# Kernel tuning notes

Measured on AMD Instinct MI355X. Metric: run time of the kernel, lower is better.

The kernel has to match this reference:

```python
"""One hybrid decoder layer: pre-RMSNorm -> parallel token mixers (dilated sliding-window attention with a
mixture of dilations, and sliding-window GQA with attention sinks) fed by ONE combined input projection ->
per-branch projection to D_MODEL -> per-channel sigmoid-gated merge -> ONE output projection -> residual;
then pre-RMSNorm -> squared-ReLU MLP -> residual.

Inputs:  x (BATCH, SEQ, D_MODEL) float32, positions (BATCH, SEQ) int32, per-layer weights with leading DEPTH axis.
Output:  (BATCH, SEQ, D_MODEL) float32.
"""
import jax, jax.numpy as jnp
from jax import lax
import numpy as np

D_MODEL = 1024
BATCH = 8
SEQ = 4096
DEPTH = 1

HEAD_DIM = 64
DIL_PAIRS = ((128, 1), (512, 4), (2048, 16))
DIL_HEADS_PER_GROUP = 4
DIL_HEADS = DIL_HEADS_PER_GROUP * len(DIL_PAIRS)
DIL_WIDTH = DIL_HEADS * HEAD_DIM
DIL_OUT_WIDTH = DIL_HEADS_PER_GROUP * HEAD_DIM
SWA_WINDOW = 128
SWA_Q_HEADS = 8
SWA_KV_HEADS = 2
SWA_Q_WIDTH = SWA_Q_HEADS * HEAD_DIM
SWA_KV_WIDTH = SWA_KV_HEADS * HEAD_DIM
ROPE_THETA = 500000.0
ROPE_DIM = HEAD_DIM // 4
D_FF = 4 * D_MODEL
BLOCK = 128
EPS = 1e-6
NEG = -1e30
IN_SIZES = (DIL_WIDTH, DIL_WIDTH, DIL_WIDTH, SWA_Q_WIDTH, SWA_KV_WIDTH, SWA_KV_WIDTH, D_MODEL, D_MODEL)
IN_WIDTH = sum(IN_SIZES)


def rmsnorm(x, g):
    xf = x.astype(jnp.float32)
    y = xf * lax.rsqrt(jnp.mean(xf * xf, axis=-1, keepdims=True) + EPS)
    return (y * g.astype(jnp.float32)).astype(x.dtype)


def rope_tables(positions):
    inv_freq = ROPE_THETA ** (-jnp.arange(0, ROPE_DIM, 2, dtype=jnp.float32) / ROPE_DIM)
    ang = positions.astype(jnp.float32)[..., None] * inv_freq
    return jnp.cos(ang)[:, :, None, :], jnp.sin(ang)[:, :, None, :]


def apply_partial_rope(x, cos, sin):
    half = ROPE_DIM // 2
    xr = x[..., :ROPE_DIM].astype(jnp.float32)
    x1, x2 = xr[..., :half], xr[..., half:]
    rot = jnp.concatenate([x1 * cos - x2 * sin, x2 * cos + x1 * sin], axis=-1).astype(x.dtype)
    return jnp.concatenate([rot, x[..., ROPE_DIM:]], axis=-1)


def banded_attention(q, k, v, max_dist, sinks=None):
    """Causal banded attention over N independent sequences.
    q: (B, N, L, H, Dh); k, v: (B, N, L, Hkv, Dh). Query i sees keys j with 0 <= i - j <= max_dist (max_dist <= BLOCK).
    Optional per-head sink logits (H,) join the softmax denominator only.
    Returns out (B, N, L, H, Dh) and log-denominator lse (B, N, L, H)."""
    B, N, L, H, Dh = q.shape
    Hkv = k.shape[3]
    G = H // Hkv
    Lp = -(-L // BLOCK) * BLOCK
    pad = Lp - L
    if pad:
        cfg = ((0, 0), (0, 0), (0, pad), (0, 0), (0, 0))
        q, k, v = jnp.pad(q, cfg), jnp.pad(k, cfg), jnp.pad(v, cfg)
    nb = Lp // BLOCK
    qb = q.reshape(B, N, nb, BLOCK, Hkv, G, Dh).astype(jnp.float32)

    def band(t):
        tp = jnp.pad(t, ((0, 0), (0, 0), (BLOCK, 0), (0, 0), (0, 0)))
        tb = tp.reshape(B, N, nb + 1, BLOCK, Hkv, Dh)
        return jnp.concatenate([tb[:, :, :-1], tb[:, :, 1:]], axis=3)

    kb = band(k).astype(jnp.float32)
    vb = band(v).astype(jnp.float32)
    scale = 1.0 / np.sqrt(Dh).astype(np.float32)
    s = jnp.einsum('bnjqhgd,bnjkhd->bnjhgqk', qb, kb) * scale
    blk = jnp.arange(nb)[:, None, None]
    qpos = blk * BLOCK + jnp.arange(BLOCK)[None, :, None]
    kpos = (blk - 1) * BLOCK + jnp.arange(2 * BLOCK)[None, None, :]
    dist = qpos - kpos
    mask = (dist >= 0) & (dist <= max_dist) & (kpos >= 0)
    s = jnp.where(mask[:, None, None, :, :], s, jnp.float32(NEG))
    m = jnp.max(s, axis=-1, keepdims=True)
    if sinks is not None:
        sk = sinks.astype(jnp.float32).reshape(Hkv, G)[:, :, None, None]
        m = jnp.maximum(m, sk)
        p = jnp.exp(s - m)
        denom = jnp.sum(p, axis=-1, keepdims=True) + jnp.exp(sk - m)
    else:
        p = jnp.exp(s - m)
        denom = jnp.sum(p, axis=-1, keepdims=True)
    o = jnp.einsum('bnjhgqk,bnjkhd->bnjqhgd', p / denom, vb)
    o = o.reshape(B, N, Lp, H, Dh)[:, :, :L].astype(v.dtype)
    lse = (m + jnp.log(denom))[..., 0]
    lse = lse.transpose(0, 1, 2, 5, 3, 4).reshape(B, N, Lp, H)[:, :, :L]
    return o, lse


def dilated_attention(q, k, v):
    """LongNet-style mixture of dilations, causal. q, k, v: (B, S, DIL_HEADS, Dh).
    Head group g with (w, d): query t attends to t, t-d, ..., t-w (keys gathered by stride d, i.e. a
    sliding window of w/d+1 keys over the d-strided subsequence containing t). Head slot j of the
    three groups is combined with weights softmax_g(log denominator)."""
    B, S, _, Dh = q.shape
    outs, lses = [], []
    for g, (w, d) in enumerate(DIL_PAIRS):
        lo, hi = g * DIL_HEADS_PER_GROUP, (g + 1) * DIL_HEADS_PER_GROUP

        def strided(t):
            return t[:, :, lo:hi].reshape(B, S // d, d, DIL_HEADS_PER_GROUP, Dh).transpose(0, 2, 1, 3, 4)

        o, lse = banded_attention(strided(q), strided(k), strided(v), w // d)
        outs.append(o.transpose(0, 2, 1, 3, 4).reshape(B, S, DIL_HEADS_PER_GROUP, Dh))
        lses.append(lse.transpose(0, 2, 1, 3).reshape(B, S, DIL_HEADS_PER_GROUP))
    alpha = jax.nn.softmax(jnp.stack(lses, axis=0), axis=0)
    o = jnp.sum(alpha[..., None] * jnp.stack(outs, axis=0).astype(jnp.float32), axis=0)
    return o.reshape(B, S, DIL_OUT_WIDTH).astype(q.dtype)


def setup_inputs(seed: int = 0) -> dict:
    key = jax.random.key(seed)
    ks = jax.random.split(key, 16)
    f32 = jnp.float32

    def w(k, shape, fan_in):
        return jax.random.normal(k, shape, f32) * (fan_in ** -0.5)

    def gain(k, shape):
        return 1.0 + 0.02 * jax.random.normal(k, shape, f32)

    x = jax.random.normal(ks[0], (BATCH, SEQ, D_MODEL), f32)
    offset = jax.random.randint(ks[1], (BATCH, 1), 0, 1024, dtype=jnp.int32)
    positions = (offset + jnp.arange(SEQ, dtype=jnp.int32)[None, :]).astype(jnp.int32)
    return {
        "x": x,
        "positions": positions,
        "ln1_g": gain(ks[2], (DEPTH, D_MODEL)),
        "w_in": w(ks[3], (DEPTH, D_MODEL, IN_WIDTH), D_MODEL),
        "q_norm_a": gain(ks[4], (DEPTH, HEAD_DIM)),
        "k_norm_a": gain(ks[5], (DEPTH, HEAD_DIM)),
        "q_norm_b": gain(ks[6], (DEPTH, HEAD_DIM)),
        "k_norm_b": gain(ks[7], (DEPTH, HEAD_DIM)),
        "sinks": 0.5 * jax.random.normal(ks[8], (DEPTH, SWA_Q_HEADS), f32),
        "w_branch_a": w(ks[9], (DEPTH, DIL_OUT_WIDTH, D_MODEL), DIL_OUT_WIDTH),
        "w_branch_b": w(ks[10], (DEPTH, SWA_Q_WIDTH, D_MODEL), SWA_Q_WIDTH),
        "w_out": w(ks[11], (DEPTH, D_MODEL, D_MODEL), D_MODEL),
        "ln2_g": gain(ks[12], (DEPTH, D_MODEL)),
        "w_up": w(ks[13], (DEPTH, D_MODEL, D_FF), D_MODEL),
        "w_down": w(ks[14], (DEPTH, D_FF, D_MODEL), D_FF),
    }


def reference(x, positions, ln1_g, w_in, q_norm_a, k_norm_a, q_norm_b, k_norm_b, sinks,
              w_branch_a, w_branch_b, w_out, ln2_g, w_up, w_down):
    B, S, _ = x.shape
    cos, sin = rope_tables(positions)
    offsets = np.cumsum(np.array(IN_SIZES))[:-1].tolist()
    for l in range(DEPTH):
        h = rmsnorm(x, ln1_g[l])
        proj = h @ w_in[l]
        qa, ka, va, qb, kb, vb, ga, gb = jnp.split(proj, offsets, axis=-1)
        qa = apply_partial_rope(rmsnorm(qa.reshape(B, S, DIL_HEADS, HEAD_DIM), q_norm_a[l]), cos, sin)
        ka = apply_partial_rope(rmsnorm(ka.reshape(B, S, DIL_HEADS, HEAD_DIM), k_norm_a[l]), cos, sin)
        va = va.reshape(B, S, DIL_HEADS, HEAD_DIM)
        oa = dilated_attention(qa, ka, va)
        qb = apply_partial_rope(rmsnorm(qb.reshape(B, S, SWA_Q_HEADS, HEAD_DIM), q_norm_b[l]), cos, sin)
        kb = apply_partial_rope(rmsnorm(kb.reshape(B, S, SWA_KV_HEADS, HEAD_DIM), k_norm_b[l]), cos, sin)
        vb = vb.reshape(B, S, SWA_KV_HEADS, HEAD_DIM)
        ob, _ = banded_attention(qb[:, None], kb[:, None], vb[:, None], SWA_WINDOW - 1, sinks[l])
        ob = ob.reshape(B, S, SWA_Q_WIDTH)
        mix = jax.nn.sigmoid(ga) * (oa @ w_branch_a[l]) + jax.nn.sigmoid(gb) * (ob @ w_branch_b[l])
        x = x + mix @ w_out[l]
        h2 = rmsnorm(x, ln2_g[l])
        x = x + jnp.square(jax.nn.relu(h2 @ w_up[l])) @ w_down[l]
    return x
```

## Files before the change

kernel.hip:

```cpp
#include <hip/hip_runtime.h>
#include <cstdio>
#include <cstdint>
namespace pg8 {
#define PG8_LAS __attribute__((address_space(3)))
typedef unsigned short bf16_t;
typedef short bf16x8 __attribute__((ext_vector_type(8)));
typedef float f32x4 __attribute__((ext_vector_type(4)));
typedef unsigned u32x4 __attribute__((ext_vector_type(4)));
constexpr int BM = 256, BK = 64, HALF = 128, HTB = HALF * BK * 2  , STAGE_BYTES = 8 * HTB, NXCD = 8, WGM = 8;

__host__ __device__ __forceinline__ int lds_byte(int r, int c) { const int st = (r >> 4) * 2 + (c >> 5), rr = r & 15, cc = c & 31, ob = rr * 64 + cc * 2; return st * 1024 + (ob ^ (((ob >> 9) & 1) << 5)); }
__host__ __device__ __forceinline__ void stage_rc(int b, int& R, int& C) { const int st = b / 1024, sb = b % 1024, swz = sb ^ (((sb >> 9) & 1) << 5); R = (st >> 1) * 16 + swz / 64; C = (st & 1) * 32 + (swz % 64) / 2; }
__host__ __device__ __forceinline__ int perm32(int rho) { const int n = rho >> 4, i = rho & 15; return 8 * (i >> 2) + 4 * n + (i & 3); }

struct Unit { int pm, pn; };
struct Gemm { const bf16_t* A; const bf16_t* Bt; int M, N, K; };

struct StaticOrder {
    int nM, nN, nwg, G, c;
    __host__ __device__ void init(int M, int N, int G_, int c_) { nM = M / BM; nN = N / BM; nwg = nM * nN; G = G_; c = c_; }
    __host__ __device__ bool next(int i, Unit& u) const {
        const long L = (long)i * G + c; if (L >= nwg) return false;
        int wgid = (int)L; { const int q = nwg / NXCD, r = nwg % NXCD, xcd = wgid % NXCD, off = wgid / NXCD; wgid = (xcd < r ? xcd * (q + 1) : r * (q + 1) + (xcd - r) * q) + off; }
        const int nig = WGM * nN, gid = wgid / nig, fm = gid * WGM, gsz = (nM - fm) < WGM ? (nM - fm) : WGM;
        u.pm = fm + ((wgid % nig) % gsz); u.pn = (wgid % nig) / gsz; return true;
    }
    __device__ __forceinline__ void a_ready(const Unit&) const {}
    __device__ __forceinline__ void done(const Unit&) const {}
};
__device__ __forceinline__ unsigned cvt_pk_bf16(float lo, float hi) { unsigned r; asm volatile("v_cvt_pk_bf16_f32 %0, %1, %2" : "=v"(r) : "v"(lo), "v"(hi)); return r; }
typedef unsigned u32x2 __attribute__((ext_vector_type(2)));
constexpr float C2 = 0.125f * 1.4426950408889634f;
__device__ __forceinline__ float sigmoid_f(float v) { return __builtin_amdgcn_rcpf(1.0f + __builtin_amdgcn_exp2f(-1.4426950408889634f * v)); }
__device__ __forceinline__ f32x4 bf2_to_f4(unsigned a, unsigned b) { f32x4 r; r[0] = __uint_as_float(a << 16); r[1] = __uint_as_float(a & 0xffff0000u); r[2] = __uint_as_float(b << 16); r[3] = __uint_as_float(b & 0xffff0000u); return r; }

struct EpiInProj {
    static constexpr bool PERM = true, AFTER_DRAIN = false;
    bf16_t *QA, *KA, *VA, *QB, *KB, *VB, *GA, *GB; const float* cs; const float *qna, *kna, *qnb, *knb;
    __device__ __forceinline__ void operator()(const f32x4 (&acc)[2][2][4][2], const Unit& u, int wr, int wc, int fr, int fq) const {
        const int pn = u.pn;
        bf16_t* base; int pitch, col, mode; const float* gain = qna; float scale = 1.f;
        if (pn < 3)        { base = QA; pitch = 768; col = (pn * 4 + wc) * 64; mode = 1; gain = qna; scale = C2; }
        else if (pn < 6)   { base = KA; pitch = 768; col = ((pn - 3) * 4 + wc) * 64; mode = 1; gain = kna; }
        else if (pn < 9)   { base = VA; pitch = 768; col = ((pn - 6) * 4 + wc) * 64; mode = 0; }
        else if (pn < 11)  { base = QB; pitch = 512; col = ((pn - 9) * 4 + wc) * 64; mode = 1; gain = qnb; scale = C2; }
        else if (pn == 11) { if (wc < 2) { base = KB; pitch = 128; col = wc * 64; mode = 1; gain = knb; } else { base = VB; pitch = 128; col = (wc - 2) * 64; mode = 0; } }
        else if (pn < 16)  { base = GA; pitch = 1024; col = (pn - 12) * 256 + wc * 64; mode = 2; }
        else               { base = GB; pitch = 1024; col = (pn - 16) * 256 + wc * 64; mode = 2; }
        const int row0 = u.pm * BM + wr * 64 + fr;
        if (mode == 1) {
            f32x4 g[2][2];
#pragma unroll
            for (int bj = 0; bj < 2; ++bj)
#pragma unroll
                for (int n = 0; n < 2; ++n) g[bj][n] = *(const f32x4*)(gain + 32 * bj + 8 * fq + 4 * n) * scale;
#pragma unroll
            for (int ai = 0; ai < 2; ++ai)
#pragma unroll
                for (int m = 0; m < 4; ++m) {
                    const int row = row0 + ai * HALF + m * 16;
                    const float* csr = cs + (size_t)row * 16;
                    const f32x4 c0 = *(const f32x4*)(csr), c1 = *(const f32x4*)(csr + 4), s0 = *(const f32x4*)(csr + 8), s1 = *(const f32x4*)(csr + 12);
                    float ss = 0.f;
#pragma unroll
                    for (int bj = 0; bj < 2; ++bj)
#pragma unroll
                        for (int n = 0; n < 2; ++n) { const f32x4 v = acc[ai][bj][m][n]; ss += (v[0] * v[0] + v[1] * v[1]) + (v[2] * v[2] + v[3] * v[3]); }
                    ss += __shfl_xor(ss, 16); ss += __shfl_xor(ss, 32);
                    const float rinv = rsqrtf(ss * (1.0f / 64.0f) + 1e-6f);
                    f32x4 y[2][2];
#pragma unroll
                    for (int bj = 0; bj < 2; ++bj)
#pragma unroll
                        for (int n = 0; n < 2; ++n) y[bj][n] = acc[ai][bj][m][n] * rinv * g[bj][n];
                    f32x4 p0, p1;
#pragma unroll
                    for (int i = 0; i < 4; ++i) { p0[i] = __shfl_xor(y[0][0][i], 16); p1[i] = __shfl_xor(y[0][1][i], 16); }
                    if (fq == 0) { y[0][0] = y[0][0] * c0 - p0 * s0; y[0][1] = y[0][1] * c1 - p1 * s1; }
                    else if (fq == 1) { y[0][0] = y[0][0] * c0 + p0 * s0; y[0][1] = y[0][1] * c1 + p1 * s1; }
                    bf16_t* rowp = base + (size_t)row * pitch + col + 8 * fq;
#pragma unroll
                    for (int bj = 0; bj < 2; ++bj) { u32x4 w; w.x = cvt_pk_bf16(y[bj][0][0], y[bj][0][1]); w.y = cvt_pk_bf16(y[bj][0][2], y[bj][0][3]); w.z = cvt_pk_bf16(y[bj][1][0], y[bj][1][1]); w.w = cvt_pk_bf16(y[bj][1][2], y[bj][1][3]);
                        *(u32x4*)(rowp + 32 * bj) = w; }
                }
        } else {
#pragma unroll
            for (int ai = 0; ai < 2; ++ai)
#pragma unroll
                for (int m = 0; m < 4; ++m) {
                    const int row = row0 + ai * HALF + m * 16;
                    bf16_t* rowp = base + (size_t)row * pitch + col + 8 * fq;
#pragma unroll
                    for (int bj = 0; bj < 2; ++bj) { f32x4 v0 = acc[ai][bj][m][0], v1 = acc[ai][bj][m][1];
                        if (mode == 2) {
#pragma unroll
                            for (int i = 0; i < 4; ++i) { v0[i] = sigmoid_f(v0[i]); v1[i] = sigmoid_f(v1[i]); } }
                        u32x4 w; w.x = cvt_pk_bf16(v0[0], v0[1]); w.y = cvt_pk_bf16(v0[2], v0[3]); w.z = cvt_pk_bf16(v1[0], v1[1]); w.w = cvt_pk_bf16(v1[2], v1[3]);
                        *(u32x4*)(rowp + 32 * bj) = w; }
                }
        }
    }
};
struct EpiMergeA {
    static constexpr bool PERM = true, AFTER_DRAIN = false;
    const bf16_t* G; float* T;
    __device__ __forceinline__ void operator()(const f32x4 (&acc)[2][2][4][2], const Unit& u, int wr, int wc, int fr, int fq) const {
        const int row0 = u.pm * BM + wr * 64 + fr, col0 = u.pn * BM + wc * 32 + 8 * fq;
#pragma unroll
        for (int ai = 0; ai < 2; ++ai)
#pragma unroll
            for (int m = 0; m < 4; ++m) { const size_t off = (size_t)(row0 + ai * HALF + m * 16) * 1024 + col0;
#pragma unroll
                for (int bj = 0; bj < 2; ++bj) { const u32x4 gw = *(const u32x4*)(G + off + bj * HALF);
                    *(f32x4*)(T + off + bj * HALF) = acc[ai][bj][m][0] * bf2_to_f4(gw.x, gw.y);
                    *(f32x4*)(T + off + bj * HALF + 4) = acc[ai][bj][m][1] * bf2_to_f4(gw.z, gw.w); } }
    }
};
struct EpiMergeB {
    static constexpr bool PERM = true, AFTER_DRAIN = false;
    const bf16_t* G; const float* T; bf16_t* MIX;
    __device__ __forceinline__ void operator()(const f32x4 (&acc)[2][2][4][2], const Unit& u, int wr, int wc, int fr, int fq) const {
        const int row0 = u.pm * BM + wr * 64 + fr, col0 = u.pn * BM + wc * 32 + 8 * fq;
#pragma unroll
        for (int ai = 0; ai < 2; ++ai)
#pragma unroll
            for (int m = 0; m < 4; ++m) { const size_t off = (size_t)(row0 + ai * HALF + m * 16) * 1024 + col0;
#pragma unroll
                for (int bj = 0; bj < 2; ++bj) { const u32x4 gw = *(const u32x4*)(G + off + bj * HALF);
                    const f32x4 t0 = *(const f32x4*)(T + off + bj * HALF), t1 = *(const f32x4*)(T + off + bj * HALF + 4);
                    const f32x4 v0 = t0 + acc[ai][bj][m][0] * bf2_to_f4(gw.x, gw.y), v1 = t1 + acc[ai][bj][m][1] * bf2_to_f4(gw.z, gw.w);
                    u32x4 w; w.x = cvt_pk_bf16(v0[0], v0[1]); w.y = cvt_pk_bf16(v0[2], v0[3]); w.z = cvt_pk_bf16(v1[0], v1[1]); w.w = cvt_pk_bf16(v1[2], v1[3]);
                    *(u32x4*)(MIX + off + bj * HALF) = w; } }
    }
};
struct EpiOutProj {
    static constexpr bool PERM = false, AFTER_DRAIN = false;
    const float* X; float* OUT; bf16_t* XN; float* SS;
    __device__ __forceinline__ void operator()(const f32x4 (&acc)[2][2][4][2], const Unit& u, int wr, int wc, int fr, int fq) const {
        const int row0 = u.pm * BM + wr * 64 + fr, col0 = u.pn * BM + wc * 32 + 4 * fq;
#pragma unroll
        for (int ai = 0; ai < 2; ++ai)
#pragma unroll
            for (int m = 0; m < 4; ++m) { const int row = row0 + ai * HALF + m * 16; const size_t off = (size_t)row * 1024 + col0; float ss = 0.f;
#pragma unroll
                for (int bj = 0; bj < 2; ++bj)
#pragma unroll
                    for (int n = 0; n < 2; ++n) { const f32x4 v = *(const f32x4*)(X + off + bj * HALF + n * 16) + acc[ai][bj][m][n];
                        *(f32x4*)(OUT + off + bj * HALF + n * 16) = v; ss += (v[0] * v[0] + v[1] * v[1]) + (v[2] * v[2] + v[3] * v[3]);
                        u32x2 w; w.x = cvt_pk_bf16(v[0], v[1]); w.y = cvt_pk_bf16(v[2], v[3]); *(u32x2*)(XN + off + bj * HALF + n * 16) = w; }
                ss += __shfl_xor(ss, 16); ss += __shfl_xor(ss, 32);
                if (fq == 0) SS[(size_t)row * 16 + u.pn * 4 + wc] = ss; }
    }
};
struct EpiUp {
    static constexpr bool PERM = true, AFTER_DRAIN = false;
    const float* SS; bf16_t* H;
    __device__ __forceinline__ void operator()(const f32x4 (&acc)[2][2][4][2], const Unit& u, int wr, int wc, int fr, int fq) const {
        const int row0 = u.pm * BM + wr * 64 + fr, col0 = u.pn * BM + wc * 32 + 8 * fq;
#pragma unroll
        for (int ai = 0; ai < 2; ++ai)
#pragma unroll
            for (int m = 0; m < 4; ++m) { const int row = row0 + ai * HALF + m * 16;
                const f32x4 a = *(const f32x4*)(SS + (size_t)row * 16), b = *(const f32x4*)(SS + (size_t)row * 16 + 4), c = *(const f32x4*)(SS + (size_t)row * 16 + 8), d = *(const f32x4*)(SS + (size_t)row * 16 + 12);
                const f32x4 s4 = (a + b) + (c + d); const float r = rsqrtf(((s4[0] + s4[1]) + (s4[2] + s4[3])) * (1.0f / 1024.0f) + 1e-6f);
                bf16_t* rowp = H + (size_t)row * 4096 + col0;
#pragma unroll
                for (int bj = 0; bj < 2; ++bj) { f32x4 v0 = acc[ai][bj][m][0] * r, v1 = acc[ai][bj][m][1] * r;
#pragma unroll
                    for (int i = 0; i < 4; ++i) { v0[i] = fmaxf(v0[i], 0.f); v0[i] *= v0[i]; v1[i] = fmaxf(v1[i], 0.f); v1[i] *= v1[i]; }
                    u32x4 w; w.x = cvt_pk_bf16(v0[0], v0[1]); w.y = cvt_pk_bf16(v0[2], v0[3]); w.z = cvt_pk_bf16(v1[0], v1[1]); w.w = cvt_pk_bf16(v1[2], v1[3]);
                    *(u32x4*)(rowp + bj * HALF) = w; } }
    }
};
struct EpiDown {
    static constexpr bool PERM = false, AFTER_DRAIN = false;
    float* OUT;
    __device__ __forceinline__ void operator()(const f32x4 (&acc)[2][2][4][2], const Unit& u, int wr, int wc, int fr, int fq) const {
        const int row0 = u.pm * BM + wr * 64 + fr, col0 = u.pn * BM + wc * 32 + 4 * fq;
#pragma unroll
        for (int ai = 0; ai < 2; ++ai)
#pragma unroll
            for (int m = 0; m < 4; ++m) { float* rowp = OUT + (size_t)(row0 + ai * HALF + m * 16) * 1024 + col0;
#pragma unroll
                for (int bj = 0; bj < 2; ++bj)
#pragma unroll
                    for (int n = 0; n < 2; ++n) { f32x4* p = (f32x4*)(rowp + bj * HALF + n * 16); *p = *p + acc[ai][bj][m][n]; } }
    }
};
template <class Epi, class Sched, bool ALIGN_EPI = false, bool SP2 = false>
__device__ __forceinline__ void gemm_phase(PG8_LAS unsigned char* lds, const Gemm g, const Sched& S, const Epi& E, const int wave_in  ) {
    int tid_; asm volatile("v_mbcnt_lo_u32_b32 %0, -1, 0\n\tv_mbcnt_hi_u32_b32 %0, -1, %0" : "=v"(tid_)); tid_ += wave_in * 64;
    const int tid = tid_, wid = wave_in, lane = tid & 63, wr = wid >> 2, wc = wid & 3, fr = lane & 15, fq = lane >> 4;
    const int K = g.K, nt = K / BK;
    unsigned voffA[2], voffB[2];
#pragma unroll
    for (int i = 0; i < 2; ++i) { int R, C; stage_rc(tid * 16 + i * 8192, R, C); const int Rb = Epi::PERM ? ((R & ~31) + perm32(R & 31)) : R;
        voffA[i] = (unsigned)(R * K + C) * 2u; voffB[i] = (unsigned)(Rb * K + C) * 2u; }
    const size_t kstep = (size_t)(BK * 2);
    const size_t hstep = (size_t)HALF * K * 2;
    const size_t tstep = 2 * hstep;
    const unsigned ldsw = (unsigned)wid * 1024u;
    const int aoff = lds_byte(wr * 64 + fr, fq * 8), boff = lds_byte(wc * 32 + fr, fq * 8);
#define PG8_SA(b, h) (((b) * 2 + (h)) * HTB)
#define PG8_SB(b, h) ((4 + (b) * 2 + (h)) * HTB)
#define PG8_STAGE(bufoff, gbase, voff) do { _Pragma("unroll") for (int _i = 0; _i < 2; ++_i) \
        __builtin_amdgcn_global_load_lds((const unsigned*)((const char*)(gbase) + (voff)[_i]), (PG8_LAS unsigned*)(lds + (bufoff) + ldsw + _i * 8192), 16, 0, 0); } while (0)
#define PG8_LDA(dst, b, h) do { _Pragma("unroll") for (int m = 0; m < 4; ++m) _Pragma("unroll") for (int k = 0; k < 2; ++k) dst[m][k] = *(const PG8_LAS bf16x8*)(lds + PG8_SA(b, h) + aoff + m * 2048 + k * 1024); } while (0)
#define PG8_LDB(dst, b, h) do { _Pragma("unroll") for (int n = 0; n < 2; ++n) _Pragma("unroll") for (int k = 0; k < 2; ++k) dst[n][k] = *(const PG8_LAS bf16x8*)(lds + PG8_SB(b, h) + boff + n * 2048 + k * 1024); } while (0)
#define PG8_MMA(ai, bj, At, Bt) do { __builtin_amdgcn_s_setprio(1); _Pragma("unroll") for (int m = 0; m < 4; ++m) _Pragma("unroll") for (int n = 0; n < 2; ++n) _Pragma("unroll") for (int k = 0; k < 2; ++k) \
        acc[ai][bj][m][n] = __builtin_amdgcn_mfma_f32_16x16x32_bf16(Bt[n][k], At[m][k], acc[ai][bj][m][n], 0, 0, 0); __builtin_amdgcn_s_setprio(0); } while (0)
#define PG8_WAIT_V(n) asm volatile("s_waitcnt vmcnt(" #n ")" ::: "memory")
#define PG8_WAIT_L(n) asm volatile("s_waitcnt lgkmcnt(" #n ")" ::: "memory")
#define PG8_BAR __builtin_amdgcn_s_barrier()
#define PG8_SCHED __builtin_amdgcn_sched_barrier(0)
    Unit cur, nxt; int ui = 0;
    if (!S.next(0, cur)) return;
    f32x4 acc[2][2][4][2];
#pragma unroll
    for (int a = 0; a < 2; ++a)
#pragma unroll
        for (int b = 0; b < 2; ++b)
#pragma unroll
            for (int m = 0; m < 4; ++m)
#pragma unroll
                for (int n = 0; n < 2; ++n) acc[a][b][m][n] = (f32x4){0.f, 0.f, 0.f, 0.f};
    bf16x8 At[4][2], B0[2][2], B1[2][2];
    const char* cA = (const char*)g.A + (size_t)cur.pm * tstep; const char* cB = (const char*)g.Bt + (size_t)cur.pn * tstep;
    S.a_ready(cur);
    if constexpr (SP2) {
        PG8_STAGE(PG8_SB(0, 0), cB, voffB); PG8_STAGE(PG8_SB(0, 1), cB + hstep, voffB); PG8_STAGE(PG8_SA(0, 0), cA, voffA); PG8_STAGE(PG8_SA(0, 1), cA + hstep, voffA);
        if (wr == 1) PG8_BAR;
        PG8_WAIT_V(2); PG8_BAR;
        PG8_STAGE(PG8_SB(1, 0), cB + kstep, voffB); PG8_STAGE(PG8_SA(1, 0), cA + kstep, voffA); PG8_STAGE(PG8_SB(1, 1), cB + hstep + kstep, voffB);
        PG8_WAIT_V(6); PG8_BAR;
    } else {
        PG8_STAGE(PG8_SB(0, 0), cB, voffB); PG8_STAGE(PG8_SA(0, 0), cA, voffA); PG8_STAGE(PG8_SB(0, 1), cB + hstep, voffB); PG8_STAGE(PG8_SA(0, 1), cA + hstep, voffA);
        if (wr == 1) PG8_BAR;
        PG8_WAIT_V(4); PG8_BAR;
        PG8_STAGE(PG8_SB(1, 0), cB + kstep, voffB); PG8_STAGE(PG8_SA(1, 0), cA + kstep, voffA); PG8_STAGE(PG8_SB(1, 1), cB + hstep + kstep, voffB);
        PG8_WAIT_V(6); PG8_BAR;
    }
    for (;;) {
        const bool has_next = S.next(ui + 1, nxt);
        const char* nA = has_next ? (const char*)g.A + (size_t)nxt.pm * tstep : cA; const char* nB = has_next ? (const char*)g.Bt + (size_t)nxt.pn * tstep : cB;
        for (int t = 0; t < nt; t += 2) {
            const bool last = (t == nt - 2);
            const char* a1 = cA + (size_t)(t + 1) * kstep;
            const char* a2 = last ? nA : cA + (size_t)(t + 2) * kstep; const char* b2 = last ? nB : cB + (size_t)(t + 2) * kstep;
            const char* a3 = a2 + kstep; const char* b3 = b2 + kstep;
            if (last && has_next) S.a_ready(nxt);
            if constexpr (SP2) {
            PG8_LDB(B0, 0, 0); PG8_LDB(B1, 0, 1); PG8_SCHED; PG8_LDA(At, 0, 0); PG8_STAGE(PG8_SA(1, 1), a1 + hstep, voffA);
            PG8_WAIT_V(8); PG8_WAIT_L(0); PG8_BAR; PG8_MMA(0, 0, At, B0); PG8_MMA(0, 1, At, B1); PG8_BAR; PG8_SCHED;
            PG8_LDA(At, 0, 1); PG8_STAGE(PG8_SB(0, 0), b2, voffB); PG8_STAGE(PG8_SB(0, 1), b2 + hstep, voffB); PG8_STAGE(PG8_SA(0, 0), a2, voffA);
            PG8_WAIT_V(8); PG8_WAIT_L(0); PG8_BAR; PG8_MMA(1, 0, At, B0); PG8_MMA(1, 1, At, B1); PG8_BAR; PG8_SCHED;
            PG8_LDB(B0, 1, 0); PG8_LDB(B1, 1, 1); PG8_SCHED; PG8_LDA(At, 1, 0); PG8_STAGE(PG8_SA(0, 1), a2 + hstep, voffA);
            PG8_WAIT_V(8); PG8_WAIT_L(0); PG8_BAR; PG8_MMA(0, 0, At, B0); PG8_MMA(0, 1, At, B1); PG8_BAR; PG8_SCHED;
            PG8_LDA(At, 1, 1); PG8_STAGE(PG8_SB(1, 0), b3, voffB); PG8_STAGE(PG8_SB(1, 1), b3 + hstep, voffB); PG8_STAGE(PG8_SA(1, 0), a3, voffA);
            PG8_WAIT_V(8); PG8_WAIT_L(0); PG8_BAR; PG8_MMA(1, 0, At, B0); PG8_MMA(1, 1, At, B1); PG8_BAR; PG8_SCHED;
            } else {
            PG8_LDB(B0, 0, 0); PG8_SCHED; PG8_LDA(At, 0, 0); PG8_STAGE(PG8_SA(1, 1), a1 + hstep, voffA);
            PG8_WAIT_L(8); PG8_BAR; PG8_WAIT_L(0); PG8_MMA(0, 0, At, B0); PG8_BAR; PG8_SCHED;
            PG8_LDB(B1, 0, 1); PG8_STAGE(PG8_SB(0, 0), b2, voffB);
            PG8_BAR; PG8_WAIT_L(0); PG8_MMA(0, 1, At, B1); PG8_BAR;
            PG8_LDA(At, 0, 1); PG8_STAGE(PG8_SA(0, 0), a2, voffA);
            PG8_BAR; PG8_WAIT_L(0); PG8_MMA(1, 0, At, B0); PG8_BAR; PG8_SCHED;
            PG8_STAGE(PG8_SB(0, 1), b2 + hstep, voffB);
            PG8_WAIT_V(6); PG8_BAR; PG8_MMA(1, 1, At, B1); PG8_BAR;
            PG8_LDB(B0, 1, 0); PG8_SCHED; PG8_LDA(At, 1, 0); PG8_STAGE(PG8_SA(0, 1), a2 + hstep, voffA);
            PG8_WAIT_L(8); PG8_BAR; PG8_WAIT_L(0); PG8_MMA(0, 0, At, B0); PG8_BAR; PG8_SCHED;
            PG8_LDB(B1, 1, 1); PG8_STAGE(PG8_SB(1, 0), b3, voffB);
            PG8_BAR; PG8_WAIT_L(0); PG8_MMA(0, 1, At, B1); PG8_BAR;
            PG8_LDA(At, 1, 1); PG8_STAGE(PG8_SA(1, 0), a3, voffA);
            PG8_BAR; PG8_WAIT_L(0); PG8_MMA(1, 0, At, B0); PG8_BAR; PG8_SCHED;
            PG8_STAGE(PG8_SB(1, 1), b3 + hstep, voffB);
            PG8_WAIT_V(6); PG8_BAR; PG8_MMA(1, 1, At, B1); PG8_BAR;
            }
        }
        if constexpr (ALIGN_EPI) { if (wr == 0) PG8_BAR; }
        if constexpr (!Epi::AFTER_DRAIN) { E(acc, cur, wr, wc, fr, fq); S.done(cur); }
        if (!has_next) break;
#pragma unroll
        for (int a = 0; a < 2; ++a)
#pragma unroll
            for (int b = 0; b < 2; ++b)
#pragma unroll
                for (int m = 0; m < 4; ++m)
#pragma unroll
                    for (int n = 0; n < 2; ++n) acc[a][b][m][n] = (f32x4){0.f, 0.f, 0.f, 0.f};
        cur = nxt; cA = nA; cB = nB; ++ui;
        if constexpr (ALIGN_EPI) { if (wr == 1) PG8_BAR; }
    }
    PG8_WAIT_V(0);
    if constexpr (!ALIGN_EPI) { if (wr == 0) PG8_BAR; }
    PG8_BAR;
    if constexpr (Epi::AFTER_DRAIN) { E.fused(acc, cur, wr, wc, fr, fq, lds, wid, lane); S.done(cur); }
#undef PG8_SA
#undef PG8_SB
#undef PG8_STAGE
#undef PG8_LDA
#undef PG8_LDB
#undef PG8_MMA
#undef PG8_WAIT_V
#undef PG8_WAIT_L
#undef PG8_BAR
#undef PG8_SCHED
}
}
#define GAS __attribute__((address_space(1)))
#define LAS __attribute__((address_space(3)))
typedef unsigned short bf16;
typedef unsigned v4u __attribute__((ext_vector_type(4)));
typedef unsigned v2u __attribute__((ext_vector_type(2)));
typedef float f32x4 __attribute__((ext_vector_type(4)));
typedef float f32x16 __attribute__((ext_vector_type(16)));
typedef short bf16x8 __attribute__((ext_vector_type(8)));
typedef short s16x4 __attribute__((ext_vector_type(4)));
typedef GAS unsigned gu32;
#define RLX_AGENT __ATOMIC_RELAXED, __HIP_MEMORY_SCOPE_AGENT
#define LDS_WAIT() asm volatile("s_waitcnt lgkmcnt(0)" ::: "memory")
#define VM_WAIT() asm volatile("s_waitcnt vmcnt(0)" ::: "memory")
__device__ __forceinline__ unsigned f2bf(float f) { unsigned u = __builtin_bit_cast(unsigned, f); return (u + 0x7fffu + ((u >> 16) & 1u)) >> 16; }
__device__ __forceinline__ unsigned pk2(float lo, float hi) { return f2bf(lo) | (f2bf(hi) << 16); }
__device__ __forceinline__ int mk_lane_() { int l; asm volatile("v_mbcnt_lo_u32_b32 %0, -1, 0\n\tv_mbcnt_hi_u32_b32 %0, -1, %0" : "=v"(l)); return l; }
#define MK_LANE() mk_lane_()
#define XB_TMO      128
#define XB_XCNT(j)  (256  + 64 * (j))
#define XB_XSUB(j)  (1280 + 64 * (j))
#define XB_XGEN(j)  (2304 + 64 * (j))
#define XB_TOP      3328
#define XB_TOPGEN   3392
#define XCD_BAR_WORDS 3456
#define XB_SPIN_CAP (1u << 18)

__device__ __forceinline__ unsigned xb_ld(unsigned* p)              { return __hip_atomic_load(p, __ATOMIC_RELAXED, __HIP_MEMORY_SCOPE_AGENT); }
__device__ __forceinline__ unsigned xb_add(unsigned* p, unsigned v) { return __hip_atomic_fetch_add(p, v, __ATOMIC_RELAXED, __HIP_MEMORY_SCOPE_AGENT); }
__device__ __forceinline__ unsigned xb_xcc_id() { return (unsigned)__builtin_amdgcn_s_getreg((3 << 11) | 20) & 0xFu; }
#define XB_SPIN(cond, bar) do { unsigned _sp = 0; while (cond) { __builtin_amdgcn_s_sleep(1); \
    if ((++_sp & 255u) == 0u) { if (xb_ld(&(bar)[XB_TMO])) break; if (_sp > XB_SPIN_CAP) { atomicAdd(&(bar)[XB_TMO], 1u); break; } } } } while (0)

struct XcdBarrier {
    unsigned* bar; unsigned x; int wave;
    volatile LAS unsigned* st;
};

__device__ __forceinline__ XcdBarrier xcd_barrier_post(unsigned* bar, volatile LAS unsigned* st, int wave) {
    XcdBarrier b; b.bar = bar; b.x = xb_xcc_id(); b.st = st; b.wave = wave;
    if (wave == 0 && MK_LANE() == 0) (void)xb_add(&bar[XB_XCNT(b.x)], 1u);
    return b;
}
__device__ __forceinline__ void xcd_barrier_complete(unsigned* bar, unsigned x, unsigned& nloc, unsigned& nx) {
    const unsigned G = gridDim.x * gridDim.y * gridDim.z;
    unsigned sum, cnt, mine, sp = 0u;
    for (;;) {
        sum = 0u; cnt = 0u; mine = 0u;
#pragma unroll
        for (unsigned j = 0; j < 16; ++j) { const unsigned c = xb_ld(&bar[XB_XCNT(j)]); sum += c; cnt += (c > 0u) ? 1u : 0u; mine = (j == x) ? c : mine; }
        if (sum == G) break;
        __builtin_amdgcn_s_sleep(1);
        if ((++sp & 255u) == 0u) { if (xb_ld(&bar[XB_TMO])) break; if (sp > XB_SPIN_CAP) { atomicAdd(&bar[XB_TMO], 1u); break; } }
    }
    nloc = mine > 0u ? mine : 1u; nx = cnt > 0u ? cnt : 1u;
}

__device__ __forceinline__ void xcd_barrier(const XcdBarrier& b) {
    asm volatile("s_waitcnt vmcnt(0)" ::: "memory");
    __syncthreads();
    if (b.wave == 0 && MK_LANE() == 0) {
        unsigned* bar = b.bar;
        __builtin_amdgcn_s_waitcnt(0);
        unsigned nloc = b.st[0], nx = b.st[1];
        if (nloc == 0u) { xcd_barrier_complete(bar, b.x, nloc, nx); b.st[0] = nloc; b.st[1] = nx; }
        const unsigned old = xb_add(&bar[XB_XSUB(b.x)], 1u);
        const unsigned gen = old / nloc;
        if (old + 1u == (gen + 1u) * nloc) {
            __builtin_amdgcn_fence(__ATOMIC_RELEASE, "agent");
            asm volatile("s_waitcnt vmcnt(0)" ::: "memory");
            const unsigned og = xb_add(&bar[XB_TOP], 1u);
            const unsigned tg = og / nx;
            if (og + 1u == (tg + 1u) * nx) xb_add(&bar[XB_TOPGEN], 1u);
            else XB_SPIN(xb_ld(&bar[XB_TOPGEN]) == tg, bar);
            __builtin_amdgcn_fence(__ATOMIC_ACQUIRE, "agent");
            xb_add(&bar[XB_XGEN(b.x)], 1u);
            asm volatile("s_waitcnt vmcnt(0)" ::: "memory");
        } else {
            XB_SPIN(xb_ld(&bar[XB_XGEN(b.x)]) == gen, bar);
            __builtin_amdgcn_fence(__ATOMIC_ACQUIRE, "agent");
            asm volatile("s_waitcnt vmcnt(0)" ::: "memory");
        }
    }
    __syncthreads();
}
constexpr int NWAVES = 8;
constexpr int BATCH = 8, SEQ = 4096, DM = 1024, FF = 4096, INW = 5120;
constexpr int M = BATCH * SEQ;
constexpr size_t MiB = 1u << 20;
constexpr size_t WS_CTL = 0, CTL_ZERO_BYTES = 64 * 1024;
constexpr size_t WS_WIN = 2 * MiB, WS_WA = 12 * MiB, WS_WB = 13 * MiB, WS_WO = 14 * MiB, WS_W1 = 16 * MiB, WS_W2 = 24 * MiB;
constexpr size_t WS_CS = 32 * MiB, WS_SS = 34 * MiB, WS_LSE = 36 * MiB;
constexpr size_t WS_XN = 40 * MiB;
constexpr size_t WS_QA = 104 * MiB, WS_KA = 152 * MiB, WS_VA = 200 * MiB, WS_QB = 248 * MiB, WS_KB = 280 * MiB, WS_VB = 288 * MiB;
constexpr size_t WS_GA = 296 * MiB, WS_GB = 360 * MiB, WS_OA = 424 * MiB, WS_MIX = 440 * MiB, WS_END = 504 * MiB;
constexpr size_t WS_H = 104 * MiB;
static_assert(WS_H + (size_t)M * FF * 2 <= WS_GB, "hidden overlay");
constexpr int CW_BAR = 1024;
constexpr int RING_OFF = 0, RING_BYTES = 131072, LDSCTL_OFF = RING_BYTES, MISC_OFF = LDSCTL_OFF + 320, LDS_BYTES = 147456;

struct Args { const float* in[15]; float* out; unsigned char* ws; };

__device__ __forceinline__ float wave_sum(float v) {
#pragma unroll
    for (int o = 1; o < 64; o <<= 1) v += __shfl_xor(v, o);
    return v;
}
__device__ __forceinline__ void p0_transpose_item(const float* W, int K, int N, bf16* WT, bool permute, const float* kscale, LAS float* scr, int item, int lane) {
    const int nblk = N / 32, kb = item / nblk, nb = item % nblk, k0 = 64 * kb, n0 = 32 * nb;
#pragma unroll 8
    for (int i = 0; i < 32; ++i) { const int kk = 2 * i + (lane >> 5); float v = W[(size_t)(k0 + kk) * N + n0 + (lane & 31)]; if (kscale) v *= kscale[k0 + kk]; scr[kk * 33 + (lane & 31)] = v; }
    LDS_WAIT(); asm volatile("" ::: "memory");
    const int c = lane & 7;
    const int p0 = permute ? ((n0 & ~255) + 128 * ((n0 >> 5) & 1) + 32 * ((n0 >> 6) & 3)) : n0;
#pragma unroll
    for (int j = 0; j < 4; ++j) { const int n = (lane >> 3) + 8 * j; const LAS float* s = scr + (8 * c) * 33 + n;
        v4u o; o.x = pk2(s[0 * 33], s[1 * 33]); o.y = pk2(s[2 * 33], s[3 * 33]); o.z = pk2(s[4 * 33], s[5 * 33]); o.w = pk2(s[6 * 33], s[7 * 33]);
        *(GAS v4u*)(WT + (size_t)(p0 + n) * K + k0 + 8 * c) = o; }
    LDS_WAIT(); asm volatile("" ::: "memory");
}
__device__ __forceinline__ void rms_row_to_bf16(const float* xrow, const float* g, bf16* orow, int lane) {
    const GAS f32x4* xr = (const GAS f32x4*)xrow + lane; const GAS f32x4* gr = (const GAS f32x4*)g + lane;
    f32x4 v[4]; float s = 0.f;
#pragma unroll
    for (int j = 0; j < 4; ++j) { v[j] = xr[64 * j]; s += (v[j].x * v[j].x + v[j].y * v[j].y) + (v[j].z * v[j].z + v[j].w * v[j].w); }
    const float r = rsqrtf(wave_sum(s) * (1.f / DM) + 1e-6f);
    GAS unsigned long long* o8 = (GAS unsigned long long*)orow + lane;
#pragma unroll
    for (int j = 0; j < 4; ++j) { const f32x4 gg = gr[64 * j]; o8[64 * j] = (unsigned long long)pk2(v[j].x * r * gg.x, v[j].y * r * gg.y) | ((unsigned long long)pk2(v[j].z * r * gg.z, v[j].w * r * gg.w) << 32); }
}

namespace att {
constexpr int K_OFF = 0, V_OFF = 384 * 128, ATT_LDS = 2 * 384 * 128;
constexpr int N_DIL_UNITS = BATCH * 12 * 16, N_SWA_UNITS = BATCH * 8 * 16, N_UNITS = N_DIL_UNITS + N_SWA_UNITS;
__device__ __forceinline__ int crow(int r, int hi) { return (r & 3) + 8 * (r >> 2) + 4 * hi; }
struct Ptrs { bf16 *QA, *KA, *VA, *QB, *KB, *VB; float* LSE; const float* sinks; };

__device__ __forceinline__ void attn_unit(int u, const Ptrs& P, LAS unsigned char* lds, int wid) {
    int lane = MK_LANE(); asm volatile("" : "+v"(lane)); const int tid = wid * 64 + lane;
    const bf16 *Qp, *Kp, *Vp; bf16* Op; float* lsep = nullptr; long qpitch, kpitch, lpitch = 0; int i0, wlo; float sink2 = 0.f; bool has_sink = false;
    if (u < N_DIL_UNITS) {
        const int b = u / 192, rem = u % 192, head = rem >> 4, blk = rem & 15, g = head >> 2, dil = 1 << (2 * g), bps = 16 >> (2 * g), n = blk / bps, qb = blk % bps;
        const long row0 = (long)b * SEQ + n;
        Qp = P.QA + row0 * 768 + head * 64; Kp = P.KA + row0 * 768 + head * 64; Vp = P.VA + row0 * 768 + head * 64; Op = P.QA + row0 * 768 + head * 64;
        qpitch = 768L * dil; kpitch = 768L * dil; lsep = P.LSE + row0 * 12 + head; lpitch = 12L * dil; i0 = qb * 256; wlo = 0;
    } else {
        const int v = u - N_DIL_UNITS, b = v >> 7, rem = v & 127, hq = rem >> 4, qb = rem & 15;
        const long row0 = (long)b * SEQ;
        Qp = P.QB + row0 * 512 + hq * 64; Kp = P.KB + row0 * 128 + (hq >> 2) * 64; Vp = P.VB + row0 * 128 + (hq >> 2) * 64; Op = P.QB + row0 * 512 + hq * 64;
        qpitch = 512; kpitch = 128; i0 = qb * 256; wlo = 1; has_sink = true; sink2 = P.sinks[hq] * 1.4426950408889634f;
    }
    {
        v4u kreg[6], vreg[6];
#pragma unroll
        for (int j = 0; j < 6; ++j) { const int c = tid + 512 * j, r = c >> 3, ch = c & 7, i = i0 - 128 + r;
            if (i >= 0) { kreg[j] = *(const GAS v4u*)(Kp + (long)i * kpitch + ch * 8); vreg[j] = *(const GAS v4u*)(Vp + (long)i * kpitch + ch * 8); }
            else { kreg[j] = (v4u){0u, 0u, 0u, 0u}; vreg[j] = (v4u){0u, 0u, 0u, 0u}; } }
#pragma unroll
        for (int j = 0; j < 6; ++j) { const int c = tid + 512 * j, r = c >> 3, ch = c & 7;
            *(LAS v4u*)(lds + K_OFF + r * 128 + ((ch ^ ((r >> 1) & 7)) << 4)) = kreg[j];
            *(LAS v4u*)(lds + V_OFF + r * 128 + (ch << 4)) = vreg[j]; }
    }
    const int x = lane & 31, hi = lane >> 5;
    const long qrow = i0 + 32 * wid + x;
    bf16x8 qf[4];
#pragma unroll
    for (int ks = 0; ks < 4; ++ks) qf[ks] = *(const GAS bf16x8*)(Qp + qrow * qpitch + 16 * ks + 8 * hi);
    __syncthreads();
    f32x16 S[5];
#pragma unroll
    for (int c = 0; c < 5; ++c) {
        const int krow = 32 * wid + 32 * c + x;
        f32x16 a = {};
#pragma unroll
        for (int ks = 0; ks < 4; ++ks) { const bf16x8 kf = *(const LAS bf16x8*)(lds + K_OFF + krow * 128 + (((2 * ks + hi) ^ ((krow >> 1) & 7)) << 4));
            a = __builtin_amdgcn_mfma_f32_32x32x16_bf16(kf, qf[ks], a, 0, 0, 0); }
        S[c] = a;
    }
    const float NEG = -INFINITY;
#pragma unroll
    for (int r = 0; r < 16; ++r) { const int y = crow(r, hi); if (y < x + wlo) S[0][r] = NEG; if (y > x) S[4][r] = NEG; }
    if (i0 == 0 && wid < 4) {
#pragma unroll
        for (int c = 0; c < 4; ++c) if (c < 4 - wid) {
#pragma unroll
            for (int r = 0; r < 16; ++r) S[c][r] = NEG; }
    }
    float m = NEG;
#pragma unroll
    for (int c = 0; c < 5; ++c)
#pragma unroll
        for (int r = 0; r < 16; ++r) m = fmaxf(m, S[c][r]);
    m = fmaxf(m, __shfl_xor(m, 32));
    if (has_sink) m = fmaxf(m, sink2);
    float l = 0.f;
#pragma unroll
    for (int c = 0; c < 5; ++c)
#pragma unroll
        for (int r = 0; r < 16; ++r) { const float p = __builtin_amdgcn_exp2f(S[c][r] - m); S[c][r] = p; l += p; }
    l += __shfl_xor(l, 32);
    if (has_sink) l += __builtin_amdgcn_exp2f(sink2 - m);
    f32x16 o0 = {}, o1 = {};
    const LAS unsigned char* vb = lds + V_OFF + (32 * wid + 4 * hi + ((lane & 15) >> 2)) * 128 + (16 * ((lane >> 4) & 1) + 4 * (lane & 3)) * 2;
#pragma unroll
    for (int c = 0; c < 5; ++c)
#pragma unroll
        for (int s = 0; s < 2; ++s) {
            v4u pw; pw.x = pg8::cvt_pk_bf16(S[c][8 * s + 0], S[c][8 * s + 1]); pw.y = pg8::cvt_pk_bf16(S[c][8 * s + 2], S[c][8 * s + 3]);
            pw.z = pg8::cvt_pk_bf16(S[c][8 * s + 4], S[c][8 * s + 5]); pw.w = pg8::cvt_pk_bf16(S[c][8 * s + 6], S[c][8 * s + 7]);
            const bf16x8 pf = __builtin_bit_cast(bf16x8, pw);
            const LAS unsigned char* vp = vb + (32 * c + 16 * s) * 128;
            const s16x4 a0 = __builtin_bit_cast(s16x4, __builtin_amdgcn_ds_read_tr16_b64_v4i16((LAS s16x4*)(vp)));
            const s16x4 a1 = __builtin_bit_cast(s16x4, __builtin_amdgcn_ds_read_tr16_b64_v4i16((LAS s16x4*)(vp + 8 * 128)));
            const s16x4 b0 = __builtin_bit_cast(s16x4, __builtin_amdgcn_ds_read_tr16_b64_v4i16((LAS s16x4*)(vp + 64)));
            const s16x4 b1 = __builtin_bit_cast(s16x4, __builtin_amdgcn_ds_read_tr16_b64_v4i16((LAS s16x4*)(vp + 8 * 128 + 64)));
            const bf16x8 vf0 = (bf16x8){a0[0], a0[1], a0[2], a0[3], a1[0], a1[1], a1[2], a1[3]};
            const bf16x8 vf1 = (bf16x8){b0[0], b0[1], b0[2], b0[3], b1[0], b1[1], b1[2], b1[3]};
            o0 = __builtin_amdgcn_mfma_f32_32x32x16_bf16(vf0, pf, o0, 0, 0, 0);
            o1 = __builtin_amdgcn_mfma_f32_32x32x16_bf16(vf1, pf, o1, 0, 0, 0);
        }
    const float inv = 1.0f / l;
    bf16* orow = Op + qrow * qpitch;
#pragma unroll
    for (int rg = 0; rg < 4; ++rg) {
        v2u w0, w1;
        w0.x = pg8::cvt_pk_bf16(o0[4 * rg + 0] * inv, o0[4 * rg + 1] * inv); w0.y = pg8::cvt_pk_bf16(o0[4 * rg + 2] * inv, o0[4 * rg + 3] * inv);
        w1.x = pg8::cvt_pk_bf16(o1[4 * rg + 0] * inv, o1[4 * rg + 1] * inv); w1.y = pg8::cvt_pk_bf16(o1[4 * rg + 2] * inv, o1[4 * rg + 3] * inv);
        *(GAS v2u*)(orow + 8 * rg + 4 * hi) = w0; *(GAS v2u*)(orow + 32 + 8 * rg + 4 * hi) = w1;
    }
    if (lsep && hi == 0) lsep[qrow * lpitch] = m + __builtin_amdgcn_logf(l);
    __syncthreads();
}
}

__global__ void __launch_bounds__(NWAVES * 64, 2) fwd_megakernel(Args args) {
    extern __shared__ __attribute__((aligned(16))) unsigned char lds_raw[];
    LAS unsigned char* lds = (LAS unsigned char*)lds_raw;
    volatile LAS unsigned* MISC = (volatile LAS unsigned*)(lds + MISC_OFF);
    const int wave = __builtin_amdgcn_readfirstlane((int)(threadIdx.x >> 6));
#define TID() (wave * 64 + MK_LANE())
    const int G = gridDim.x, bx = blockIdx.x, vcu = (G % 8 == 0) ? (bx % 8) * (G / 8) + bx / 8 : bx;
    unsigned char* ws = args.ws;
    gu32* ctl = (gu32*)(ws + WS_CTL);
    const float* x = args.in[0]; const int* positions = (const int*)args.in[1]; const float* ln1_g = args.in[2]; const float* w_in = args.in[3];
    const float *qna = args.in[4], *kna = args.in[5], *qnb = args.in[6], *knb = args.in[7], *sinks = args.in[8];
    const float *w_a = args.in[9], *w_b = args.in[10], *w_o = args.in[11], *ln2_g = args.in[12], *w_up = args.in[13], *w_down = args.in[14];
    float* out = args.out;
    bf16 *Win_t = (bf16*)(ws + WS_WIN), *Wa_t = (bf16*)(ws + WS_WA), *Wb_t = (bf16*)(ws + WS_WB), *Wo_t = (bf16*)(ws + WS_WO), *W1_t = (bf16*)(ws + WS_W1), *W2_t = (bf16*)(ws + WS_W2);
    float *CS = (float*)(ws + WS_CS), *SS = (float*)(ws + WS_SS), *LSE = (float*)(ws + WS_LSE);
    bf16 *XN = (bf16*)(ws + WS_XN), *QA = (bf16*)(ws + WS_QA), *KA = (bf16*)(ws + WS_KA), *VA = (bf16*)(ws + WS_VA), *QB = (bf16*)(ws + WS_QB), *KB = (bf16*)(ws + WS_KB), *VB = (bf16*)(ws + WS_VB);
    bf16 *GA = (bf16*)(ws + WS_GA), *GB = (bf16*)(ws + WS_GB), *OA = (bf16*)(ws + WS_OA), *MIX = (bf16*)(ws + WS_MIX), *HB = (bf16*)(ws + WS_H);

    for (int u = TID(); u < (LDS_BYTES - LDSCTL_OFF) / 4; u += NWAVES * 64) ((LAS unsigned*)(lds + LDSCTL_OFF))[u] = 0u;
    __syncthreads();
    XcdBarrier bar = xcd_barrier_post((unsigned*)(ctl + CW_BAR), MISC + 8, wave);
    const int gw = vcu * NWAVES + wave, NGW = G * NWAVES;

    {
        LAS float* scr = (LAS float*)(lds + RING_OFF + wave * 16384);
        constexpr int I_IN = (DM / 64) * (INW / 32), I_A = (256 / 64) * (DM / 32), I_B = (512 / 64) * (DM / 32), I_O = (DM / 64) * (DM / 32), I_1 = (DM / 64) * (FF / 32), I_2 = (FF / 64) * (DM / 32);
        constexpr int NITEMS = I_IN + I_A + I_B + I_O + I_1 + I_2;
        for (int it = gw; it < NITEMS; it += NGW) {
            int r = it;
            if (r < I_IN) { p0_transpose_item(w_in, DM, INW, Win_t, true, nullptr, scr, r, MK_LANE()); continue; } r -= I_IN;
            if (r < I_A) { p0_transpose_item(w_a, 256, DM, Wa_t, false, nullptr, scr, r, MK_LANE()); continue; } r -= I_A;
            if (r < I_B) { p0_transpose_item(w_b, 512, DM, Wb_t, false, nullptr, scr, r, MK_LANE()); continue; } r -= I_B;
            if (r < I_O) { p0_transpose_item(w_o, DM, DM, Wo_t, false, nullptr, scr, r, MK_LANE()); continue; } r -= I_O;
            if (r < I_1) { p0_transpose_item(w_up, DM, FF, W1_t, false, ln2_g, scr, r, MK_LANE()); continue; } r -= I_1;
            p0_transpose_item(w_down, FF, DM, W2_t, false, nullptr, scr, r, MK_LANE());
        }
        for (int idx = (vcu * NWAVES * 64 + TID()); idx < M * 8; idx += G * NWAVES * 64) {
            const int row = idx >> 3, j = idx & 7;
            const float invf = powf(500000.0f, -(float)(2 * j) / 16.0f);
            const float ang = (float)positions[row] * invf;
            CS[(size_t)row * 16 + j] = cosf(ang); CS[(size_t)row * 16 + 8 + j] = sinf(ang);
        }
        for (int m = gw; m < M; m += NGW) rms_row_to_bf16(x + (size_t)m * DM, ln1_g, XN + (size_t)m * DM, MK_LANE());
    }
    xcd_barrier(bar);

    {
        pg8::Gemm g{XN, Win_t, M, INW, DM}; pg8::StaticOrder S; S.init(M, INW, G, bx);
        pg8::EpiInProj E{QA, KA, VA, QB, KB, VB, GA, GB, CS, qna, kna, qnb, knb};
        pg8::gemm_phase<pg8::EpiInProj, pg8::StaticOrder, true, true>(lds + RING_OFF, g, S, E, wave);
    }
    xcd_barrier(bar);

    {
        att::Ptrs P{QA, KA, VA, QB, KB, VB, LSE, sinks};
        for (int u = vcu; u < att::N_UNITS; u += G) att::attn_unit(u, P, lds + RING_OFF, wave);
    }
    xcd_barrier(bar);

    for (int t = gw; t < M; t += NGW) {
        const int lane = MK_LANE(); const int j = lane >> 4;
        const float l0 = LSE[(size_t)t * 12 + j], l1 = LSE[(size_t)t * 12 + 4 + j], l2 = LSE[(size_t)t * 12 + 8 + j];
        const float mx = fmaxf(l0, fmaxf(l1, l2));
        const float e0 = __builtin_amdgcn_exp2f(l0 - mx), e1 = __builtin_amdgcn_exp2f(l1 - mx), e2 = __builtin_amdgcn_exp2f(l2 - mx);
        const float inv = 1.0f / (e0 + e1 + e2);
        const bf16* o3 = QA + (size_t)t * 768 + 4 * lane;
        const v2u a = *(const GAS v2u*)(o3), b = *(const GAS v2u*)(o3 + 256), c = *(const GAS v2u*)(o3 + 512);
        const f32x4 fa = pg8::bf2_to_f4(a.x, a.y), fb = pg8::bf2_to_f4(b.x, b.y), fc = pg8::bf2_to_f4(c.x, c.y);
        const f32x4 r = (fa * e0 + fb * e1 + fc * e2) * inv;
        v2u w; w.x = pk2(r[0], r[1]); w.y = pk2(r[2], r[3]);
        *(GAS v2u*)(OA + (size_t)t * 256 + 4 * lane) = w;
    }
    xcd_barrier(bar);

    {
        pg8::StaticOrder S; S.init(M, DM, G, bx);
        { pg8::Gemm g{OA, Wa_t, M, DM, 256}; pg8::EpiMergeA E{GA, out};
          pg8::gemm_phase<pg8::EpiMergeA, pg8::StaticOrder, true, true>(lds + RING_OFF, g, S, E, wave); }
        VM_WAIT(); __syncthreads();
        { pg8::Gemm g{QB, Wb_t, M, DM, 512}; pg8::EpiMergeB E{GB, out, MIX};
          pg8::gemm_phase<pg8::EpiMergeB, pg8::StaticOrder, true, true>(lds + RING_OFF, g, S, E, wave); }
    }
    xcd_barrier(bar);

    {
        pg8::Gemm g{MIX, Wo_t, M, DM, DM}; pg8::StaticOrder S; S.init(M, DM, G, bx);
        pg8::EpiOutProj E{x, out, XN, SS};
        pg8::gemm_phase<pg8::EpiOutProj, pg8::StaticOrder, true, true>(lds + RING_OFF, g, S, E, wave);
    }
    xcd_barrier(bar);

    {
        pg8::Gemm g{XN, W1_t, M, FF, DM}; pg8::StaticOrder S; S.init(M, FF, G, bx);
        pg8::EpiUp E{SS, HB};
        pg8::gemm_phase<pg8::EpiUp, pg8::StaticOrder, true, true>(lds + RING_OFF, g, S, E, wave);
    }
    xcd_barrier(bar);

    {
        pg8::Gemm g{HB, W2_t, M, DM, FF}; pg8::StaticOrder S; S.init(M, DM, G, bx);
        pg8::EpiDown E{out};
        pg8::gemm_phase<pg8::EpiDown, pg8::StaticOrder, true, true>(lds + RING_OFF, g, S, E, wave);
    }
}

extern "C" void kernel_launch(void* const* d_in, const int* in_sizes, int n_in, void* d_out, int out_size, void* d_ws, size_t ws_size, hipStream_t stream) {
    static int grid = 0;
    if (grid == 0) {
        if (n_in != 15 || in_sizes[0] != M * DM || out_size != M * DM || ws_size < WS_END) { fprintf(stderr, "kernel_launch: unexpected shapes (n_in %d in0 %d out %d ws %zu)\n", n_in, n_in > 0 ? in_sizes[0] : -1, out_size, ws_size); grid = -1; return; }
        int dev = 0, cus = 0, per_cu = 0;
        if (hipGetDevice(&dev) != hipSuccess || hipDeviceGetAttribute(&cus, hipDeviceAttributeMultiprocessorCount, dev) != hipSuccess) { grid = -1; return; }
        if (hipFuncSetAttribute((const void*)fwd_megakernel, hipFuncAttributeMaxDynamicSharedMemorySize, LDS_BYTES) != hipSuccess) { fprintf(stderr, "kernel_launch: hipFuncSetAttribute failed\n"); grid = -1; return; }
        if (hipOccupancyMaxActiveBlocksPerMultiprocessor(&per_cu, (const void*)fwd_megakernel, NWAVES * 64, LDS_BYTES) != hipSuccess || per_cu < 1) { fprintf(stderr, "kernel_launch: occupancy query says %d blocks per CU\n", per_cu); (void)hipGetLastError(); grid = -1; return; }
        grid = cus;
    }
    if (grid < 0) return;
    (void)hipMemsetAsync((char*)d_ws + WS_CTL, 0, CTL_ZERO_BYTES, stream);
    Args a{};
    for (int i = 0; i < 15; ++i) a.in[i] = (const float*)d_in[i];
    a.out = (float*)d_out; a.ws = (unsigned char*)d_ws;
    hipLaunchKernelGGL(fwd_megakernel, dim3(grid), dim3(NWAVES * 64), LDS_BYTES, stream, a);
}
```

Baseline: 1.231 ms.

## Fuse both branch projections into one K=768 GEMM with mid-loop gate scaling

Merges the two branch projection GEMMs (K=256 and K=512) into a single K=768 GEMM over a concatenated [OA|OB] operand. The A-gate is folded in as a ratio sigmoid(ga)/sigmoid(gb) applied to the accumulator partway through the K loop, and the B-gate is applied in the epilogue. This removes the fp32 intermediate round trip and one grid-wide barrier, and fuses the dilation-mixture combine into the merge phase with a fixed per-CU tile assignment (PairOrder). The in-projection epilogue now precomputes the gate ratio, and the weight transpose writes both branch weights into one interleaved matrix. The gate ratio is clamped at a tiny floor and costs an extra reciprocal, which adds a small numerical risk. The fixed tile assignment also assumes the grid size matches the number of tile pairs, and MK_REPEAT profiling hooks are added.

```diff
diff --git a/kernel.hip b/kernel.hip
--- a/kernel.hip
+++ b/kernel.hip
@@ -35,7 +35,7 @@
 __device__ __forceinline__ f32x4 bf2_to_f4(unsigned a, unsigned b) { f32x4 r; r[0] = __uint_as_float(a << 16); r[1] = __uint_as_float(a & 0xffff0000u); r[2] = __uint_as_float(b << 16); r[3] = __uint_as_float(b & 0xffff0000u); return r; }
 
 struct EpiInProj {
-    static constexpr bool PERM = true, AFTER_DRAIN = false;
+    static constexpr bool PERM = true, AFTER_DRAIN = false, HAS_MID = false;
     bf16_t *QA, *KA, *VA, *QB, *KB, *VB, *GA, *GB; const float* cs; const float *qna, *kna, *qnb, *knb;
     __device__ __forceinline__ void operator()(const f32x4 (&acc)[2][2][4][2], const Unit& u, int wr, int wc, int fr, int fq) const {
         const int pn = u.pn;
@@ -45,8 +45,7 @@
         else if (pn < 9)   { base = VA; pitch = 768; col = ((pn - 6) * 4 + wc) * 64; mode = 0; }
         else if (pn < 11)  { base = QB; pitch = 512; col = ((pn - 9) * 4 + wc) * 64; mode = 1; gain = qnb; scale = C2; }
         else if (pn == 11) { if (wc < 2) { base = KB; pitch = 128; col = wc * 64; mode = 1; gain = knb; } else { base = VB; pitch = 128; col = (wc - 2) * 64; mode = 0; } }
-        else if (pn < 16)  { base = GA; pitch = 1024; col = (pn - 12) * 256 + wc * 64; mode = 2; }
-        else               { base = GB; pitch = 1024; col = (pn - 16) * 256 + wc * 64; mode = 2; }
+        else               { base = GA; pitch = 1024; col = (pn - 12) * 128 + wc * 32; mode = 2; }
         const int row0 = u.pm * BM + wr * 64 + fr;
         if (mode == 1) {
             f32x4 g[2][2];
@@ -83,6 +82,21 @@
                     for (int bj = 0; bj < 2; ++bj) { u32x4 w; w.x = cvt_pk_bf16(y[bj][0][0], y[bj][0][1]); w.y = cvt_pk_bf16(y[bj][0][2], y[bj][0][3]); w.z = cvt_pk_bf16(y[bj][1][0], y[bj][1][1]); w.w = cvt_pk_bf16(y[bj][1][2], y[bj][1][3]);
                         *(u32x4*)(rowp + 32 * bj) = w; }
                 }
+        } else if (mode == 2) {
+#pragma unroll
+            for (int ai = 0; ai < 2; ++ai)
+#pragma unroll
+                for (int m = 0; m < 4; ++m) {
+                    const size_t off = (size_t)(row0 + ai * HALF + m * 16) * 1024 + col + 8 * fq;
+                    f32x4 r0, r1, b0, b1;
+#pragma unroll
+                    for (int i = 0; i < 4; ++i) { b0[i] = fmaxf(sigmoid_f(acc[ai][1][m][0][i]), 8.673617379884035e-19f); b1[i] = fmaxf(sigmoid_f(acc[ai][1][m][1][i]), 8.673617379884035e-19f);
+                        r0[i] = sigmoid_f(acc[ai][0][m][0][i]) * __builtin_amdgcn_rcpf(b0[i]); r1[i] = sigmoid_f(acc[ai][0][m][1][i]) * __builtin_amdgcn_rcpf(b1[i]); }
+                    u32x4 w; w.x = cvt_pk_bf16(r0[0], r0[1]); w.y = cvt_pk_bf16(r0[2], r0[3]); w.z = cvt_pk_bf16(r1[0], r1[1]); w.w = cvt_pk_bf16(r1[2], r1[3]);
+                    *(u32x4*)(GA + off) = w;
+                    w.x = cvt_pk_bf16(b0[0], b0[1]); w.y = cvt_pk_bf16(b0[2], b0[3]); w.z = cvt_pk_bf16(b1[0], b1[1]); w.w = cvt_pk_bf16(b1[2], b1[3]);
+                    *(u32x4*)(GB + off) = w;
+                }
         } else {
 #pragma unroll
             for (int ai = 0; ai < 2; ++ai)
@@ -91,19 +105,33 @@
                     const int row = row0 + ai * HALF + m * 16;
                     bf16_t* rowp = base + (size_t)row * pitch + col + 8 * fq;
 #pragma unroll
-                    for (int bj = 0; bj < 2; ++bj) { f32x4 v0 = acc[ai][bj][m][0], v1 = acc[ai][bj][m][1];
-                        if (mode == 2) {
-#pragma unroll
-                            for (int i = 0; i < 4; ++i) { v0[i] = sigmoid_f(v0[i]); v1[i] = sigmoid_f(v1[i]); } }
+                    for (int bj = 0; bj < 2; ++bj) { const f32x4 v0 = acc[ai][bj][m][0], v1 = acc[ai][bj][m][1];
                         u32x4 w; w.x = cvt_pk_bf16(v0[0], v0[1]); w.y = cvt_pk_bf16(v0[2], v0[3]); w.z = cvt_pk_bf16(v1[0], v1[1]); w.w = cvt_pk_bf16(v1[2], v1[3]);
                         *(u32x4*)(rowp + 32 * bj) = w; }
                 }
         }
     }
 };
-struct EpiMergeA {
-    static constexpr bool PERM = true, AFTER_DRAIN = false;
-    const bf16_t* G; float* T;
+struct EpiMerge {
+    static constexpr bool PERM = true, AFTER_DRAIN = false, HAS_MID = true;
+    const bf16_t* GA; const bf16_t* GB; bf16_t* MIX; int tmid;
+    __device__ __forceinline__ void mid(f32x4 (&acc)[2][2][4][2], const Unit& u, int wr, int wc, int fr, int fq) const {
+        unsigned base = (unsigned)((u.pm * BM + wr * 64 + fr) * 1024 + u.pn * BM + wc * 32 + 8 * fq);
+        asm volatile("" : "+v"(base));
+        u32x4 rw[2][4][2];
+#pragma unroll
+        for (int ai = 0; ai < 2; ++ai)
+#pragma unroll
+            for (int m = 0; m < 4; ++m)
+#pragma unroll
+                for (int bj = 0; bj < 2; ++bj) rw[ai][m][bj] = *(const u32x4*)(GA + base + (unsigned)((ai * HALF + m * 16) * 1024 + bj * HALF));
+#pragma unroll
+        for (int ai = 0; ai < 2; ++ai)
+#pragma unroll
+            for (int m = 0; m < 4; ++m)
+#pragma unroll
+                for (int bj = 0; bj < 2; ++bj) { acc[ai][bj][m][0] *= bf2_to_f4(rw[ai][m][bj].x, rw[ai][m][bj].y); acc[ai][bj][m][1] *= bf2_to_f4(rw[ai][m][bj].z, rw[ai][m][bj].w); }
+    }
     __device__ __forceinline__ void operator()(const f32x4 (&acc)[2][2][4][2], const Unit& u, int wr, int wc, int fr, int fq) const {
         const int row0 = u.pm * BM + wr * 64 + fr, col0 = u.pn * BM + wc * 32 + 8 * fq;
 #pragma unroll
@@ -111,30 +139,20 @@
 #pragma unroll
             for (int m = 0; m < 4; ++m) { const size_t off = (size_t)(row0 + ai * HALF + m * 16) * 1024 + col0;
 #pragma unroll
-                for (int bj = 0; bj < 2; ++bj) { const u32x4 gw = *(const u32x4*)(G + off + bj * HALF);
-                    *(f32x4*)(T + off + bj * HALF) = acc[ai][bj][m][0] * bf2_to_f4(gw.x, gw.y);
-                    *(f32x4*)(T + off + bj * HALF + 4) = acc[ai][bj][m][1] * bf2_to_f4(gw.z, gw.w); } }
-    }
-};
-struct EpiMergeB {
-    static constexpr bool PERM = true, AFTER_DRAIN = false;
-    const bf16_t* G; const float* T; bf16_t* MIX;
-    __device__ __forceinline__ void operator()(const f32x4 (&acc)[2][2][4][2], const Unit& u, int wr, int wc, int fr, int fq) const {
-        const int row0 = u.pm * BM + wr * 64 + fr, col0 = u.pn * BM + wc * 32 + 8 * fq;
-#pragma unroll
-        for (int ai = 0; ai < 2; ++ai)
-#pragma unroll
-            for (int m = 0; m < 4; ++m) { const size_t off = (size_t)(row0 + ai * HALF + m * 16) * 1024 + col0;
-#pragma unroll
-                for (int bj = 0; bj < 2; ++bj) { const u32x4 gw = *(const u32x4*)(G + off + bj * HALF);
-                    const f32x4 t0 = *(const f32x4*)(T + off + bj * HALF), t1 = *(const f32x4*)(T + off + bj * HALF + 4);
-                    const f32x4 v0 = t0 + acc[ai][bj][m][0] * bf2_to_f4(gw.x, gw.y), v1 = t1 + acc[ai][bj][m][1] * bf2_to_f4(gw.z, gw.w);
+                for (int bj = 0; bj < 2; ++bj) { const u32x4 gb = *(const u32x4*)(GB + off + bj * HALF);
+                    const f32x4 v0 = acc[ai][bj][m][0] * bf2_to_f4(gb.x, gb.y), v1 = acc[ai][bj][m][1] * bf2_to_f4(gb.z, gb.w);
                     u32x4 w; w.x = cvt_pk_bf16(v0[0], v0[1]); w.y = cvt_pk_bf16(v0[2], v0[3]); w.z = cvt_pk_bf16(v1[0], v1[1]); w.w = cvt_pk_bf16(v1[2], v1[3]);
                     *(u32x4*)(MIX + off + bj * HALF) = w; } }
     }
 };
+struct PairOrder {
+    int v;
+    __device__ __forceinline__ bool next(int i, Unit& u) const { if (i >= 2) return false; u.pm = v >> 1; u.pn = 2 * (v & 1) + i; return true; }
+    __device__ __forceinline__ void a_ready(const Unit&) const {}
+    __device__ __forceinline__ void done(const Unit&) const {}
+};
 struct EpiOutProj {
-    static constexpr bool PERM = false, AFTER_DRAIN = false;
+    static constexpr bool PERM = false, AFTER_DRAIN = false, HAS_MID = false;
     const float* X; float* OUT; bf16_t* XN; float* SS;
     __device__ __forceinline__ void operator()(const f32x4 (&acc)[2][2][4][2], const Unit& u, int wr, int wc, int fr, int fq) const {
         const int row0 = u.pm * BM + wr * 64 + fr, col0 = u.pn * BM + wc * 32 + 4 * fq;
@@ -153,7 +171,7 @@
     }
 };
 struct EpiUp {
-    static constexpr bool PERM = true, AFTER_DRAIN = false;
+    static constexpr bool PERM = true, AFTER_DRAIN = false, HAS_MID = false;
     const float* SS; bf16_t* H;
     __device__ __forceinline__ void operator()(const f32x4 (&acc)[2][2][4][2], const Unit& u, int wr, int wc, int fr, int fq) const {
         const int row0 = u.pm * BM + wr * 64 + fr, col0 = u.pn * BM + wc * 32 + 8 * fq;
@@ -173,18 +191,18 @@
     }
 };
 struct EpiDown {
-    static constexpr bool PERM = false, AFTER_DRAIN = false;
-    float* OUT;
+    static constexpr bool PERM = false, AFTER_DRAIN = false, HAS_MID = false;
+    const float* X1; float* OUT;
     __device__ __forceinline__ void operator()(const f32x4 (&acc)[2][2][4][2], const Unit& u, int wr, int wc, int fr, int fq) const {
         const int row0 = u.pm * BM + wr * 64 + fr, col0 = u.pn * BM + wc * 32 + 4 * fq;
 #pragma unroll
         for (int ai = 0; ai < 2; ++ai)
 #pragma unroll
-            for (int m = 0; m < 4; ++m) { float* rowp = OUT + (size_t)(row0 + ai * HALF + m * 16) * 1024 + col0;
+            for (int m = 0; m < 4; ++m) { const size_t off = (size_t)(row0 + ai * HALF + m * 16) * 1024 + col0;
 #pragma unroll
                 for (int bj = 0; bj < 2; ++bj)
 #pragma unroll
-                    for (int n = 0; n < 2; ++n) { f32x4* p = (f32x4*)(rowp + bj * HALF + n * 16); *p = *p + acc[ai][bj][m][n]; } }
+                    for (int n = 0; n < 2; ++n) { *(f32x4*)(OUT + off + bj * HALF + n * 16) = *(const f32x4*)(X1 + off + bj * HALF + n * 16) + acc[ai][bj][m][n]; } }
     }
 };
 template <class Epi, class Sched, bool ALIGN_EPI = false, bool SP2 = false>
@@ -244,6 +262,7 @@
         const bool has_next = S.next(ui + 1, nxt);
         const char* nA = has_next ? (const char*)g.A + (size_t)nxt.pm * tstep : cA; const char* nB = has_next ? (const char*)g.Bt + (size_t)nxt.pn * tstep : cB;
         for (int t = 0; t < nt; t += 2) {
+            if constexpr (Epi::HAS_MID) { if (t == E.tmid) E.mid(acc, cur, wr, wc, fr, fq); }
             const bool last = (t == nt - 2);
             const char* a1 = cA + (size_t)(t + 1) * kstep;
             const char* a2 = last ? nA : cA + (size_t)(t + 2) * kstep; const char* b2 = last ? nB : cB + (size_t)(t + 2) * kstep;
@@ -391,6 +410,10 @@
     }
     __syncthreads();
 }
+#ifndef MK_REPEAT
+#define MK_REPEAT -1
+#endif
+#define REPS(k) ((MK_REPEAT == (k)) ? 2 : 1)
 constexpr int NWAVES = 8;
 constexpr int BATCH = 8, SEQ = 4096, DM = 1024, FF = 4096, INW = 5120;
 constexpr int M = BATCH * SEQ;
@@ -400,7 +423,8 @@
 constexpr size_t WS_CS = 32 * MiB, WS_SS = 34 * MiB, WS_LSE = 36 * MiB;
 constexpr size_t WS_XN = 40 * MiB;
 constexpr size_t WS_QA = 104 * MiB, WS_KA = 152 * MiB, WS_VA = 200 * MiB, WS_QB = 248 * MiB, WS_KB = 280 * MiB, WS_VB = 288 * MiB;
-constexpr size_t WS_GA = 296 * MiB, WS_GB = 360 * MiB, WS_OA = 424 * MiB, WS_MIX = 440 * MiB, WS_END = 504 * MiB;
+constexpr size_t WS_GA = 296 * MiB, WS_GB = 360 * MiB, WS_OAB = 424 * MiB, WS_END = 472 * MiB;
+constexpr size_t WS_MIX = 152 * MiB;
 constexpr size_t WS_H = 104 * MiB;
 static_assert(WS_H + (size_t)M * FF * 2 <= WS_GB, "hidden overlay");
 constexpr int CW_BAR = 1024;
@@ -413,17 +437,19 @@
     for (int o = 1; o < 64; o <<= 1) v += __shfl_xor(v, o);
     return v;
 }
-__device__ __forceinline__ void p0_transpose_item(const float* W, int K, int N, bf16* WT, bool permute, const float* kscale, LAS float* scr, int item, int lane) {
+__device__ __forceinline__ void p0_transpose_item(const float* W, int K, int N, bf16* WT, int ldt  , bool permute, const float* kscale, LAS float* scr, int item, int lane) {
     const int nblk = N / 32, kb = item / nblk, nb = item % nblk, k0 = 64 * kb, n0 = 32 * nb;
 #pragma unroll 8
     for (int i = 0; i < 32; ++i) { const int kk = 2 * i + (lane >> 5); float v = W[(size_t)(k0 + kk) * N + n0 + (lane & 31)]; if (kscale) v *= kscale[k0 + kk]; scr[kk * 33 + (lane & 31)] = v; }
     LDS_WAIT(); asm volatile("" ::: "memory");
     const int c = lane & 7;
-    const int p0 = permute ? ((n0 & ~255) + 128 * ((n0 >> 5) & 1) + 32 * ((n0 >> 6) & 3)) : n0;
+    int p0 = n0;
+    if (permute) { if (n0 < 3072) p0 = (n0 & ~255) + 128 * ((n0 >> 5) & 1) + 32 * ((n0 >> 6) & 3);
+                   else { const int ch = (n0 - 3072) & 1023; p0 = 3072 + 256 * (ch >> 7) + ((n0 >= 4096) ? 128 : 0) + (ch & 127); } }
 #pragma unroll
     for (int j = 0; j < 4; ++j) { const int n = (lane >> 3) + 8 * j; const LAS float* s = scr + (8 * c) * 33 + n;
         v4u o; o.x = pk2(s[0 * 33], s[1 * 33]); o.y = pk2(s[2 * 33], s[3 * 33]); o.z = pk2(s[4 * 33], s[5 * 33]); o.w = pk2(s[6 * 33], s[7 * 33]);
-        *(GAS v4u*)(WT + (size_t)(p0 + n) * K + k0 + 8 * c) = o; }
+        *(GAS v4u*)(WT + (size_t)(p0 + n) * ldt + k0 + 8 * c) = o; }
     LDS_WAIT(); asm volatile("" ::: "memory");
 }
 __device__ __forceinline__ void rms_row_to_bf16(const float* xrow, const float* g, bf16* orow, int lane) {
@@ -441,20 +467,20 @@
 constexpr int K_OFF = 0, V_OFF = 384 * 128, ATT_LDS = 2 * 384 * 128;
 constexpr int N_DIL_UNITS = BATCH * 12 * 16, N_SWA_UNITS = BATCH * 8 * 16, N_UNITS = N_DIL_UNITS + N_SWA_UNITS;
 __device__ __forceinline__ int crow(int r, int hi) { return (r & 3) + 8 * (r >> 2) + 4 * hi; }
-struct Ptrs { bf16 *QA, *KA, *VA, *QB, *KB, *VB; float* LSE; const float* sinks; };
+struct Ptrs { bf16 *QA, *KA, *VA, *QB, *KB, *VB, *OA3, *OB; float* LSE; const float* sinks; };
 
 __device__ __forceinline__ void attn_unit(int u, const Ptrs& P, LAS unsigned char* lds, int wid) {
     int lane = MK_LANE(); asm volatile("" : "+v"(lane)); const int tid = wid * 64 + lane;
-    const bf16 *Qp, *Kp, *Vp; bf16* Op; float* lsep = nullptr; long qpitch, kpitch, lpitch = 0; int i0, wlo; float sink2 = 0.f; bool has_sink = false;
+    const bf16 *Qp, *Kp, *Vp; bf16* Op; float* lsep = nullptr; long qpitch, kpitch, opitch, lpitch = 0; int i0, wlo; float sink2 = 0.f; bool has_sink = false;
     if (u < N_DIL_UNITS) {
         const int b = u / 192, rem = u % 192, head = rem >> 4, blk = rem & 15, g = head >> 2, dil = 1 << (2 * g), bps = 16 >> (2 * g), n = blk / bps, qb = blk % bps;
         const long row0 = (long)b * SEQ + n;
-        Qp = P.QA + row0 * 768 + head * 64; Kp = P.KA + row0 * 768 + head * 64; Vp = P.VA + row0 * 768 + head * 64; Op = P.QA + row0 * 768 + head * 64;
-        qpitch = 768L * dil; kpitch = 768L * dil; lsep = P.LSE + row0 * 12 + head; lpitch = 12L * dil; i0 = qb * 256; wlo = 0;
+        Qp = P.QA + row0 * 768 + head * 64; Kp = P.KA + row0 * 768 + head * 64; Vp = P.VA + row0 * 768 + head * 64; Op = P.OA3 + row0 * 768 + head * 64;
+        qpitch = 768L * dil; kpitch = 768L * dil; opitch = qpitch; lsep = P.LSE + row0 * 12 + head; lpitch = 12L * dil; i0 = qb * 256; wlo = 0;
     } else {
         const int v = u - N_DIL_UNITS, b = v >> 7, rem = v & 127, hq = rem >> 4, qb = rem & 15;
         const long row0 = (long)b * SEQ;
-        Qp = P.QB + row0 * 512 + hq * 64; Kp = P.KB + row0 * 128 + (hq >> 2) * 64; Vp = P.VB + row0 * 128 + (hq >> 2) * 64; Op = P.QB + row0 * 512 + hq * 64;
+        Qp = P.QB + row0 * 512 + hq * 64; Kp = P.KB + row0 * 128 + (hq >> 2) * 64; Vp = P.VB + row0 * 128 + (hq >> 2) * 64; Op = P.OB + row0 * 768 + 256 + hq * 64; opitch = 768;
         qpitch = 512; kpitch = 128; i0 = qb * 256; wlo = 1; has_sink = true; sink2 = P.sinks[hq] * 1.4426950408889634f;
     }
     {
@@ -527,7 +553,7 @@
             o1 = __builtin_amdgcn_mfma_f32_32x32x16_bf16(vf1, pf, o1, 0, 0, 0);
         }
     const float inv = 1.0f / l;
-    bf16* orow = Op + qrow * qpitch;
+    bf16* orow = Op + qrow * opitch;
 #pragma unroll
     for (int rg = 0; rg < 4; ++rg) {
         v2u w0, w1;
@@ -553,28 +579,28 @@
     const float *qna = args.in[4], *kna = args.in[5], *qnb = args.in[6], *knb = args.in[7], *sinks = args.in[8];
     const float *w_a = args.in[9], *w_b = args.in[10], *w_o = args.in[11], *ln2_g = args.in[12], *w_up = args.in[13], *w_down = args.in[14];
     float* out = args.out;
-    bf16 *Win_t = (bf16*)(ws + WS_WIN), *Wa_t = (bf16*)(ws + WS_WA), *Wb_t = (bf16*)(ws + WS_WB), *Wo_t = (bf16*)(ws + WS_WO), *W1_t = (bf16*)(ws + WS_W1), *W2_t = (bf16*)(ws + WS_W2);
+    bf16 *Win_t = (bf16*)(ws + WS_WIN), *Wab_t = (bf16*)(ws + WS_WA), *Wo_t = (bf16*)(ws + WS_WO), *W1_t = (bf16*)(ws + WS_W1), *W2_t = (bf16*)(ws + WS_W2);
     float *CS = (float*)(ws + WS_CS), *SS = (float*)(ws + WS_SS), *LSE = (float*)(ws + WS_LSE);
     bf16 *XN = (bf16*)(ws + WS_XN), *QA = (bf16*)(ws + WS_QA), *KA = (bf16*)(ws + WS_KA), *VA = (bf16*)(ws + WS_VA), *QB = (bf16*)(ws + WS_QB), *KB = (bf16*)(ws + WS_KB), *VB = (bf16*)(ws + WS_VB);
-    bf16 *GA = (bf16*)(ws + WS_GA), *GB = (bf16*)(ws + WS_GB), *OA = (bf16*)(ws + WS_OA), *MIX = (bf16*)(ws + WS_MIX), *HB = (bf16*)(ws + WS_H);
+    bf16 *GA = (bf16*)(ws + WS_GA), *GB = (bf16*)(ws + WS_GB), *OAB = (bf16*)(ws + WS_OAB), *MIX = (bf16*)(ws + WS_MIX), *HB = (bf16*)(ws + WS_H);
 
     for (int u = TID(); u < (LDS_BYTES - LDSCTL_OFF) / 4; u += NWAVES * 64) ((LAS unsigned*)(lds + LDSCTL_OFF))[u] = 0u;
     __syncthreads();
     XcdBarrier bar = xcd_barrier_post((unsigned*)(ctl + CW_BAR), MISC + 8, wave);
     const int gw = vcu * NWAVES + wave, NGW = G * NWAVES;
 
-    {
+    for (int rep = 0; rep < REPS(0); ++rep) {
         LAS float* scr = (LAS float*)(lds + RING_OFF + wave * 16384);
         constexpr int I_IN = (DM / 64) * (INW / 32), I_A = (256 / 64) * (DM / 32), I_B = (512 / 64) * (DM / 32), I_O = (DM / 64) * (DM / 32), I_1 = (DM / 64) * (FF / 32), I_2 = (FF / 64) * (DM / 32);
         constexpr int NITEMS = I_IN + I_A + I_B + I_O + I_1 + I_2;
         for (int it = gw; it < NITEMS; it += NGW) {
             int r = it;
-            if (r < I_IN) { p0_transpose_item(w_in, DM, INW, Win_t, true, nullptr, scr, r, MK_LANE()); continue; } r -= I_IN;
-            if (r < I_A) { p0_transpose_item(w_a, 256, DM, Wa_t, false, nullptr, scr, r, MK_LANE()); continue; } r -= I_A;
-            if (r < I_B) { p0_transpose_item(w_b, 512, DM, Wb_t, false, nullptr, scr, r, MK_LANE()); continue; } r -= I_B;
-            if (r < I_O) { p0_transpose_item(w_o, DM, DM, Wo_t, false, nullptr, scr, r, MK_LANE()); continue; } r -= I_O;
-            if (r < I_1) { p0_transpose_item(w_up, DM, FF, W1_t, false, ln2_g, scr, r, MK_LANE()); continue; } r -= I_1;
-            p0_transpose_item(w_down, FF, DM, W2_t, false, nullptr, scr, r, MK_LANE());
+            if (r < I_IN) { p0_transpose_item(w_in, DM, INW, Win_t, DM, true, nullptr, scr, r, MK_LANE()); continue; } r -= I_IN;
+            if (r < I_A) { p0_transpose_item(w_a, 256, DM, Wab_t, 768, false, nullptr, scr, r, MK_LANE()); continue; } r -= I_A;
+            if (r < I_B) { p0_transpose_item(w_b, 512, DM, Wab_t + 256, 768, false, nullptr, scr, r, MK_LANE()); continue; } r -= I_B;
+            if (r < I_O) { p0_transpose_item(w_o, DM, DM, Wo_t, DM, false, nullptr, scr, r, MK_LANE()); continue; } r -= I_O;
+            if (r < I_1) { p0_transpose_item(w_up, DM, FF, W1_t, DM, false, ln2_g, scr, r, MK_LANE()); continue; } r -= I_1;
+            p0_transpose_item(w_down, FF, DM, W2_t, FF, false, nullptr, scr, r, MK_LANE());
         }
         for (int idx = (vcu * NWAVES * 64 + TID()); idx < M * 8; idx += G * NWAVES * 64) {
             const int row = idx >> 3, j = idx & 7;
@@ -583,65 +609,70 @@
             CS[(size_t)row * 16 + j] = cosf(ang); CS[(size_t)row * 16 + 8 + j] = sinf(ang);
         }
         for (int m = gw; m < M; m += NGW) rms_row_to_bf16(x + (size_t)m * DM, ln1_g, XN + (size_t)m * DM, MK_LANE());
-    }
-    xcd_barrier(bar);
-
-    {
+        xcd_barrier(bar);
+    }
+
+    for (int rep = 0; rep < REPS(1); ++rep) {
         pg8::Gemm g{XN, Win_t, M, INW, DM}; pg8::StaticOrder S; S.init(M, INW, G, bx);
         pg8::EpiInProj E{QA, KA, VA, QB, KB, VB, GA, GB, CS, qna, kna, qnb, knb};
         pg8::gemm_phase<pg8::EpiInProj, pg8::StaticOrder, true, true>(lds + RING_OFF, g, S, E, wave);
-    }
-    xcd_barrier(bar);
-
-    {
-        att::Ptrs P{QA, KA, VA, QB, KB, VB, LSE, sinks};
+        xcd_barrier(bar);
+    }
+
+    for (int rep = 0; rep < REPS(2); ++rep) {
+        const bool dummy = (REPS(2) == 2) && rep == 0;
+        att::Ptrs P{QA, KA, VA, QB, KB, VB, dummy ? (bf16*)out : QA, dummy ? (bf16*)out + (size_t)M * 768 : OAB, dummy ? out + (size_t)M * 768 : LSE, sinks};
         for (int u = vcu; u < att::N_UNITS; u += G) att::attn_unit(u, P, lds + RING_OFF, wave);
-    }
-    xcd_barrier(bar);
-
-    for (int t = gw; t < M; t += NGW) {
-        const int lane = MK_LANE(); const int j = lane >> 4;
-        const float l0 = LSE[(size_t)t * 12 + j], l1 = LSE[(size_t)t * 12 + 4 + j], l2 = LSE[(size_t)t * 12 + 8 + j];
-        const float mx = fmaxf(l0, fmaxf(l1, l2));
-        const float e0 = __builtin_amdgcn_exp2f(l0 - mx), e1 = __builtin_amdgcn_exp2f(l1 - mx), e2 = __builtin_amdgcn_exp2f(l2 - mx);
-        const float inv = 1.0f / (e0 + e1 + e2);
-        const bf16* o3 = QA + (size_t)t * 768 + 4 * lane;
-        const v2u a = *(const GAS v2u*)(o3), b = *(const GAS v2u*)(o3 + 256), c = *(const GAS v2u*)(o3 + 512);
-        const f32x4 fa = pg8::bf2_to_f4(a.x, a.y), fb = pg8::bf2_to_f4(b.x, b.y), fc = pg8::bf2_to_f4(c.x, c.y);
-        const f32x4 r = (fa * e0 + fb * e1 + fc * e2) * inv;
-        v2u w; w.x = pk2(r[0], r[1]); w.y = pk2(r[2], r[3]);
-        *(GAS v2u*)(OA + (size_t)t * 256 + 4 * lane) = w;
-    }
-    xcd_barrier(bar);
-
-    {
-        pg8::StaticOrder S; S.init(M, DM, G, bx);
-        { pg8::Gemm g{OA, Wa_t, M, DM, 256}; pg8::EpiMergeA E{GA, out};
-          pg8::gemm_phase<pg8::EpiMergeA, pg8::StaticOrder, true, true>(lds + RING_OFF, g, S, E, wave); }
+        xcd_barrier(bar);
+    }
+
+    for (int rep = 0; rep < REPS(4); ++rep) {
+        const int pm = vcu >> 1;
+        {
+            const int lane = MK_LANE(); const int j = lane >> 4;
+            for (int r0 = wave; r0 < 256; r0 += 8 * NWAVES) {
+                float l0[8], l1[8], l2[8]; v2u a[8], b[8], c[8];
+#pragma unroll
+                for (int q = 0; q < 8; ++q) { const size_t t = (size_t)pm * 256 + r0 + q * NWAVES; l0[q] = LSE[t * 12 + j]; l1[q] = LSE[t * 12 + 4 + j]; l2[q] = LSE[t * 12 + 8 + j];
+                    const bf16* o3 = QA + t * 768 + 4 * lane; a[q] = *(const GAS v2u*)(o3); b[q] = *(const GAS v2u*)(o3 + 256); c[q] = *(const GAS v2u*)(o3 + 512); }
+#pragma unroll
+                for (int q = 0; q < 8; ++q) { const size_t t = (size_t)pm * 256 + r0 + q * NWAVES;
+                    const float mx = fmaxf(l0[q], fmaxf(l1[q], l2[q]));
+                    const float e0 = __builtin_amdgcn_exp2f(l0[q] - mx), e1 = __builtin_amdgcn_exp2f(l1[q] - mx), e2 = __builtin_amdgcn_exp2f(l2[q] - mx);
+                    const float inv = 1.0f / (e0 + e1 + e2);
+                    const f32x4 fa = pg8::bf2_to_f4(a[q].x, a[q].y), fb = pg8::bf2_to_f4(b[q].x, b[q].y), fc = pg8::bf2_to_f4(c[q].x, c[q].y);
+                    const f32x4 r = (fa * e0 + fb * e1 + fc * e2) * inv;
+                    v2u w; w.x = pk2(r[0], r[1]); w.y = pk2(r[2], r[3]);
+                    *(GAS v2u*)(OAB + t * 768 + 4 * lane) = w; }
+            }
+        }
         VM_WAIT(); __syncthreads();
-        { pg8::Gemm g{QB, Wb_t, M, DM, 512}; pg8::EpiMergeB E{GB, out, MIX};
-          pg8::gemm_phase<pg8::EpiMergeB, pg8::StaticOrder, true, true>(lds + RING_OFF, g, S, E, wave); }
-    }
-    xcd_barrier(bar);
-
-    {
+        pg8::Gemm g{OAB, Wab_t, M, DM, 768}; pg8::PairOrder S{vcu};
+        pg8::EpiMerge E{GA, GB, MIX, 4};
+        pg8::gemm_phase<pg8::EpiMerge, pg8::PairOrder, true, true>(lds + RING_OFF, g, S, E, wave);
+        xcd_barrier(bar);
+    }
+
+    for (int rep = 0; rep < REPS(5); ++rep) {
         pg8::Gemm g{MIX, Wo_t, M, DM, DM}; pg8::StaticOrder S; S.init(M, DM, G, bx);
         pg8::EpiOutProj E{x, out, XN, SS};
         pg8::gemm_phase<pg8::EpiOutProj, pg8::StaticOrder, true, true>(lds + RING_OFF, g, S, E, wave);
-    }
-    xcd_barrier(bar);
-
-    {
+        xcd_barrier(bar);
+    }
+
+    for (int rep = 0; rep < REPS(6); ++rep) {
         pg8::Gemm g{XN, W1_t, M, FF, DM}; pg8::StaticOrder S; S.init(M, FF, G, bx);
         pg8::EpiUp E{SS, HB};
         pg8::gemm_phase<pg8::EpiUp, pg8::StaticOrder, true, true>(lds + RING_OFF, g, S, E, wave);
-    }
-    xcd_barrier(bar);
-
-    {
+        xcd_barrier(bar);
+    }
+
+    for (int rep = 0; rep < REPS(7); ++rep) {
+        const bool dummy = (REPS(7) == 2) && rep == 0;
         pg8::Gemm g{HB, W2_t, M, DM, FF}; pg8::StaticOrder S; S.init(M, DM, G, bx);
-        pg8::EpiDown E{out};
+        pg8::EpiDown E{out, dummy ? (float*)(ws + WS_GB) : out};
         pg8::gemm_phase<pg8::EpiDown, pg8::StaticOrder, true, true>(lds + RING_OFF, g, S, E, wave);
+        if (rep + 1 < REPS(7)) xcd_barrier(bar);
     }
 }
 
```

New measurement: 1.184 ms. -3.8%, faster.
